# Performance work log

Hardware: AMD Instinct MI355X
Metric: run time of the kernel (lower is better)

Reference implementation:

```python
"""Hybrid bidirectional encoder trunk (DEPTH layers) applied to two request groups with shared weights.

Inputs: x_prompt (BATCH, SEQ, D_MODEL), x_sample (DEC_BATCH, DEC_SEQ, D_MODEL), then the weights.
Outputs: (y_prompt (BATCH, SEQ, D_MODEL), y_sample (DEC_BATCH, DEC_SEQ, D_MODEL)).

Per layer (sandwich RMSNorm around every sub-layer):
  x += 1/2 * post(SwiGLU_1(pre(x)))
  x += post(Mixer(pre(x)))   Mixer = parallel {bidirectional RG-LRU, bidirectional S5, dilated window attention}
  x += 1/2 * post(SwiGLU_2(pre(x)))
"""
import math
import numpy as np
import jax
import jax.numpy as jnp
from jax import lax

D_MODEL = 2048
BATCH = 4
SEQ = 2048
DEPTH = 2
DEC_BATCH = 1
DEC_SEQ = 16384

LRU_WIDTH = D_MODEL // 2
LRU_BLOCKS = 16
LRU_BLOCK_W = LRU_WIDTH // LRU_BLOCKS
LRU_CONV_W = 4
LRU_C = 8.0
S5_WIDTH = D_MODEL // 2
S5_GROUP_CH = 16
S5_GROUPS = S5_WIDTH // S5_GROUP_CH
S5_STATE = 64
HEAD_DIM = 64
ATT_GROUPS = ((128, 1), (512, 4), (2048, 16))
N_ATT_GROUPS = 3
ATT_WIDTH = 3 * D_MODEL // 4
ATT_HEADS = ATT_WIDTH // HEAD_DIM
HEADS_PER_GROUP = ATT_HEADS // N_ATT_GROUPS
ATT_OUT = HEADS_PER_GROUP * HEAD_DIM
Q_BLOCK = 128
REL_BUCKETS = 32
REL_MAX_DIST = 1024
D_FF = 11 * D_MODEL // 4
N_NORMS = 6
N_IN = 2 * LRU_WIDTH + S5_WIDTH + 3 * ATT_WIDTH + 3 * D_MODEL
RMS_EPS = 1e-6
NEG_INF = -1e30


def _t5_buckets(rel):
    half = REL_BUCKETS // 2
    max_exact = half // 2
    sign = (rel > 0).astype(np.int32) * half
    n = np.abs(rel)
    large = max_exact + (np.log(np.maximum(n, 1) / max_exact)
                         / np.log(REL_MAX_DIST / max_exact) * (half - max_exact)).astype(np.int32)
    large = np.minimum(large, half - 1)
    return sign + np.where(n < max_exact, n, large)


def _rmsnorm(x, g):
    x32 = x.astype(jnp.float32)
    y = x32 * lax.rsqrt(jnp.mean(x32 * x32, axis=-1, keepdims=True) + RMS_EPS)
    return (y * g.astype(jnp.float32)).astype(x.dtype)


def _swiglu(h, w1, w3, w2):
    return (jax.nn.silu(h @ w1) * (h @ w3)) @ w2


def _centred_dwconv(x, w, b):
    T = x.shape[1]
    left = LRU_CONV_W // 2
    xp = jnp.pad(x, ((0, 0), (left, LRU_CONV_W - 1 - left), (0, 0)))
    y = b
    for kk in range(LRU_CONV_W):
        y = y + xp[:, kk:kk + T] * w[kk]
    return y


def _linear_combine(e1, e2):
    a1, b1 = e1
    a2, b2 = e2
    return a1 * a2, a2 * b1 + b2


def _complex_combine(e1, e2):
    ar1, ai1, br1, bi1 = e1
    ar2, ai2, br2, bi2 = e2
    return (ar2 * ar1 - ai2 * ai1, ar2 * ai1 + ai2 * ar1,
            ar2 * br1 - ai2 * bi1 + br2, ar2 * bi1 + ai2 * br1 + bi2)


def _rglru_direction(xc, wa, ba, wx, bx, lam, reverse):
    B, T, W = xc.shape
    xb = xc.reshape(B, T, LRU_BLOCKS, LRU_BLOCK_W)
    r = jax.nn.sigmoid(jnp.einsum('btni,nij->btnj', xb, wa).reshape(B, T, W) + ba)
    i = jax.nn.sigmoid(jnp.einsum('btni,nij->btnj', xb, wx).reshape(B, T, W) + bx)
    log_a = -LRU_C * r * jax.nn.softplus(-lam.astype(jnp.float32))
    a = jnp.exp(log_a)
    b = jnp.sqrt(-jnp.expm1(2.0 * log_a)) * (i * xc)
    _, h = lax.associative_scan(_linear_combine, (a, b), axis=1, reverse=reverse)
    return h


def _s5_direction(u, lam_re, lam_im, log_dt, b_re, b_im, c_re, c_im, reverse):
    B, T, _ = u.shape
    lr = lam_re.astype(jnp.float32)
    li = lam_im.astype(jnp.float32)
    dt = jnp.exp(log_dt.astype(jnp.float32))[:, None]
    mag = jnp.exp(lr * dt)
    ar = mag * jnp.cos(li * dt)
    ai = mag * jnp.sin(li * dt)
    den = lr * lr + li * li
    cr = ((ar - 1.0) * lr + ai * li) / den
    ci = (ai * lr - (ar - 1.0) * li) / den
    bbr = cr[..., None] * b_re - ci[..., None] * b_im
    bbi = cr[..., None] * b_im + ci[..., None] * b_re
    ug = u.reshape(B, T, S5_GROUPS, S5_GROUP_CH)
    bur = jnp.einsum('btgc,gpc->btgp', ug, bbr)
    bui = jnp.einsum('btgc,gpc->btgp', ug, bbi)
    arb = jnp.broadcast_to(ar, bur.shape)
    aib = jnp.broadcast_to(ai, bur.shape)
    _, _, xr, xi = lax.associative_scan(_complex_combine, (arb, aib, bur, bui), axis=1, reverse=reverse)
    y = jnp.einsum('btgp,gcp->btgc', xr, c_re) - jnp.einsum('btgp,gcp->btgc', xi, c_im)
    return y.reshape(B, T, S5_WIDTH)


def _dilated_attention(q, k, v, rel_bias):
    B, T, H, Dh = q.shape
    n_blk = T // Q_BLOCK
    q = q * (HEAD_DIM ** -0.5)
    specs = []
    for g, (window, dil) in enumerate(ATT_GROUPS):
        n_side = (window // 2) // dil
        offs = dil * np.arange(-n_side, n_side + 1)
        hs = slice(g * HEADS_PER_GROUP, (g + 1) * HEADS_PER_GROUP)
        bias = rel_bias[_t5_buckets(offs)][:, hs].T.astype(jnp.float32)
        specs.append((offs, bias, q[:, :, hs], k[:, :, hs], v[:, :, hs]))

    def block(i):
        pos = i * Q_BLOCK + jnp.arange(Q_BLOCK)
        outs, lses = [], []
        for offs, bias, qg, kg, vg in specs:
            idx = pos[:, None] + offs[None, :]
            valid = (idx >= 0) & (idx < T)
            idx = jnp.clip(idx, 0, T - 1)
            qb = lax.dynamic_slice_in_dim(qg, i * Q_BLOCK, Q_BLOCK, axis=1)
            kb = jnp.take(kg, idx, axis=1)
            vb = jnp.take(vg, idx, axis=1)
            s = jnp.einsum('bqhd,bqjhd->bhqj', qb, kb).astype(jnp.float32) + bias[None, :, None, :]
            s = jnp.where(valid[None, None], s, NEG_INF)
            lse = jax.nn.logsumexp(s, axis=-1)
            p = jnp.exp(s - lse[..., None])
            outs.append(jnp.einsum('bhqj,bqjhd->bqhd', p, vb.astype(jnp.float32)))
            lses.append(lse)
        wts = jnp.transpose(jax.nn.softmax(jnp.stack(lses, axis=-1), axis=-1), (0, 2, 1, 3))
        o = jnp.sum(jnp.stack(outs, axis=-1) * wts[..., None, :], axis=-1)
        return o.reshape(B, Q_BLOCK, ATT_OUT).astype(q.dtype)

    y = lax.map(block, jnp.arange(n_blk))
    return jnp.transpose(y, (1, 0, 2, 3)).reshape(B, T, ATT_OUT)


def _mixer(h, w_in, conv_w, conv_b, lru_wa, lru_ba, lru_wx, lru_bx, lru_L,
           lam_re, lam_im, log_dt, b_re, b_im, c_re, c_im, s5_d, glu_w, glu_b,
           w_br_lru, w_br_s5, w_br_att, w_out, rel_bias):
    B, T, _ = h.shape
    z = h @ w_in
    cuts = np.cumsum([LRU_WIDTH, LRU_WIDTH, S5_WIDTH, ATT_WIDTH, ATT_WIDTH, ATT_WIDTH, D_MODEL, D_MODEL])
    xl, gl, u, q, k, v, ga, gb, gc = jnp.split(z, [int(c) for c in cuts], axis=-1)
    xc = _centred_dwconv(xl, conv_w, conv_b).astype(jnp.float32)
    y_lru = (_rglru_direction(xc, lru_wa[0], lru_ba[0], lru_wx[0], lru_bx[0], lru_L[0], False)
             + _rglru_direction(xc, lru_wa[1], lru_ba[1], lru_wx[1], lru_bx[1], lru_L[1], True))
    y_lru = y_lru.astype(h.dtype) * jax.nn.gelu(gl)
    u32 = u.astype(jnp.float32)
    y = (_s5_direction(u32, lam_re[0], lam_im[0], log_dt[0], b_re[0], b_im[0], c_re[0], c_im[0], False)
         + _s5_direction(u32, lam_re[1], lam_im[1], log_dt[1], b_re[1], b_im[1], c_re[1], c_im[1], True)
         + s5_d * u32)
    y1 = jax.nn.gelu(y)
    y_s5 = (y1 * jax.nn.sigmoid(y1 @ glu_w + glu_b)).astype(h.dtype)
    y_att = _dilated_attention(q.reshape(B, T, ATT_HEADS, HEAD_DIM), k.reshape(B, T, ATT_HEADS, HEAD_DIM),
                               v.reshape(B, T, ATT_HEADS, HEAD_DIM), rel_bias)
    m = (jax.nn.sigmoid(ga) * (y_lru @ w_br_lru)
         + jax.nn.sigmoid(gb) * (y_s5 @ w_br_s5)
         + jax.nn.sigmoid(gc) * (y_att @ w_br_att))
    return m @ w_out


def _trunk(x, params):
    (norm_g, w_in, lru_conv_w, lru_conv_b, lru_wa, lru_ba, lru_wx, lru_bx, lru_L,
     s5_lam_re, s5_lam_im, s5_log_dt, s5_b_re, s5_b_im, s5_c_re, s5_c_im, s5_d, s5_glu_w, s5_glu_b,
     rel_bias, w_br_lru, w_br_s5, w_br_att, w_out, ffn_w1, ffn_w3, ffn_w2) = params
    for l in range(DEPTH):
        g = norm_g[l]
        h = _rmsnorm(x, g[0])
        x = x + 0.5 * _rmsnorm(_swiglu(h, ffn_w1[l, 0], ffn_w3[l, 0], ffn_w2[l, 0]), g[1])
        h = _rmsnorm(x, g[2])
        mix = _mixer(h, w_in[l], lru_conv_w[l], lru_conv_b[l], lru_wa[l], lru_ba[l], lru_wx[l], lru_bx[l], lru_L[l],
                     s5_lam_re[l], s5_lam_im[l], s5_log_dt[l], s5_b_re[l], s5_b_im[l], s5_c_re[l], s5_c_im[l],
                     s5_d[l], s5_glu_w[l], s5_glu_b[l], w_br_lru[l], w_br_s5[l], w_br_att[l], w_out[l], rel_bias)
        x = x + _rmsnorm(mix, g[3])
        h = _rmsnorm(x, g[4])
        x = x + 0.5 * _rmsnorm(_swiglu(h, ffn_w1[l, 1], ffn_w3[l, 1], ffn_w2[l, 1]), g[5])
    return x


def setup_inputs(seed: int = 0) -> dict:
    key = jax.random.key(seed)
    ks = jax.random.split(key, 32)
    f32 = jnp.float32
    L, D = DEPTH, D_MODEL

    def nrm(k, shape, scale):
        return jax.random.normal(k, shape, f32) * scale

    x_prompt = nrm(ks[0], (BATCH, SEQ, D), 1.0)
    x_sample = nrm(ks[1], (DEC_BATCH, DEC_SEQ, D), 1.0)
    norm_g = 1.0 + nrm(ks[2], (L, N_NORMS, D), 0.02)
    w_in = nrm(ks[3], (L, D, N_IN), D ** -0.5)
    lru_conv_w = nrm(ks[4], (L, LRU_CONV_W, LRU_WIDTH), LRU_CONV_W ** -0.5)
    lru_conv_b = nrm(ks[5], (L, LRU_WIDTH), 0.01)
    lru_wa = nrm(ks[6], (L, 2, LRU_BLOCKS, LRU_BLOCK_W, LRU_BLOCK_W), LRU_BLOCK_W ** -0.5)
    lru_ba = nrm(ks[7], (L, 2, LRU_WIDTH), 0.01)
    lru_wx = nrm(ks[8], (L, 2, LRU_BLOCKS, LRU_BLOCK_W, LRU_BLOCK_W), LRU_BLOCK_W ** -0.5)
    lru_bx = nrm(ks[9], (L, 2, LRU_WIDTH), 0.01)
    a_init = jax.random.uniform(ks[10], (L, 2, LRU_WIDTH), f32, 0.9, 0.999) ** (1.0 / LRU_C)
    lru_L = jnp.log(a_init) - jnp.log1p(-a_init)
    n_idx = jnp.arange(S5_STATE, dtype=f32)
    s5_lam_re = -0.5 + nrm(ks[11], (L, 2, S5_GROUPS, S5_STATE), 0.02)
    s5_lam_im = jnp.pi * n_idx + nrm(ks[12], (L, 2, S5_GROUPS, S5_STATE), 0.02)
    s5_log_dt = jax.random.uniform(ks[13], (L, 2, S5_GROUPS), f32, math.log(1e-3), math.log(1e-1))
    s5_b_re = nrm(ks[14], (L, 2, S5_GROUPS, S5_STATE, S5_GROUP_CH), (2 * S5_GROUP_CH) ** -0.5)
    s5_b_im = nrm(ks[15], (L, 2, S5_GROUPS, S5_STATE, S5_GROUP_CH), (2 * S5_GROUP_CH) ** -0.5)
    s5_c_re = nrm(ks[16], (L, 2, S5_GROUPS, S5_GROUP_CH, S5_STATE), 0.5)
    s5_c_im = nrm(ks[17], (L, 2, S5_GROUPS, S5_GROUP_CH, S5_STATE), 0.5)
    s5_d = nrm(ks[18], (L, S5_WIDTH), 1.0)
    s5_glu_w = nrm(ks[19], (L, S5_WIDTH, S5_WIDTH), S5_WIDTH ** -0.5)
    s5_glu_b = nrm(ks[20], (L, S5_WIDTH), 0.01)
    rel_bias = nrm(ks[21], (REL_BUCKETS, ATT_HEADS), 0.5)
    w_br_lru = nrm(ks[22], (L, LRU_WIDTH, D), LRU_WIDTH ** -0.5)
    w_br_s5 = nrm(ks[23], (L, S5_WIDTH, D), S5_WIDTH ** -0.5)
    w_br_att = nrm(ks[24], (L, ATT_OUT, D), ATT_OUT ** -0.5)
    w_out = nrm(ks[25], (L, D, D), D ** -0.5)
    ffn_w1 = nrm(ks[26], (L, 2, D, D_FF), D ** -0.5)
    ffn_w3 = nrm(ks[27], (L, 2, D, D_FF), D ** -0.5)
    ffn_w2 = nrm(ks[28], (L, 2, D_FF, D), D_FF ** -0.5)
    return {'x_prompt': x_prompt, 'x_sample': x_sample, 'norm_g': norm_g, 'w_in': w_in,
            'lru_conv_w': lru_conv_w, 'lru_conv_b': lru_conv_b, 'lru_wa': lru_wa, 'lru_ba': lru_ba,
            'lru_wx': lru_wx, 'lru_bx': lru_bx, 'lru_L': lru_L,
            's5_lam_re': s5_lam_re, 's5_lam_im': s5_lam_im, 's5_log_dt': s5_log_dt,
            's5_b_re': s5_b_re, 's5_b_im': s5_b_im, 's5_c_re': s5_c_re, 's5_c_im': s5_c_im,
            's5_d': s5_d, 's5_glu_w': s5_glu_w, 's5_glu_b': s5_glu_b, 'rel_bias': rel_bias,
            'w_br_lru': w_br_lru, 'w_br_s5': w_br_s5, 'w_br_att': w_br_att, 'w_out': w_out,
            'ffn_w1': ffn_w1, 'ffn_w3': ffn_w3, 'ffn_w2': ffn_w2}


def reference(x_prompt, x_sample, norm_g, w_in, lru_conv_w, lru_conv_b, lru_wa, lru_ba, lru_wx, lru_bx, lru_L,
              s5_lam_re, s5_lam_im, s5_log_dt, s5_b_re, s5_b_im, s5_c_re, s5_c_im, s5_d, s5_glu_w, s5_glu_b,
              rel_bias, w_br_lru, w_br_s5, w_br_att, w_out, ffn_w1, ffn_w3, ffn_w2):
    params = (norm_g, w_in, lru_conv_w, lru_conv_b, lru_wa, lru_ba, lru_wx, lru_bx, lru_L,
              s5_lam_re, s5_lam_im, s5_log_dt, s5_b_re, s5_b_im, s5_c_re, s5_c_im, s5_d, s5_glu_w, s5_glu_b,
              rel_bias, w_br_lru, w_br_s5, w_br_att, w_out, ffn_w1, ffn_w3, ffn_w2)
    y_prompt = _trunk(x_prompt, params)
    y_sample = _trunk(x_sample, params)
    return (y_prompt, y_sample)
```

## Files before the change

### kernel.hip

```cpp
#include <hip/hip_runtime.h>
#include <hip/hip_cooperative_groups.h>
#include <cstdio>
namespace cg = cooperative_groups;

#ifndef ONE_LAUNCH
#define ONE_LAUNCH 1
#endif

#define LAS __attribute__((address_space(3)))
typedef unsigned short bf16_t;
typedef short bf16x8 __attribute__((ext_vector_type(8)));
typedef float f32x4 __attribute__((ext_vector_type(4)));
typedef unsigned u32x4 __attribute__((ext_vector_type(4)));
typedef unsigned u32x2 __attribute__((ext_vector_type(2)));

constexpr int DM = 2048, MT = 24576, DFF = 5632, NSUB = MT / 16, NCHK = MT / 64;
constexpr float RMS_EPS = 1e-6f;
constexpr int LDS_BYTES = 147456;

constexpr size_t MiB = (size_t)1 << 20;
constexpr size_t SM_G = 0, SM_Y = 8 * MiB, SM_APOW = 24 * MiB, SM_BBAR = 26 * MiB, SM_KD = 27 * MiB, SM_LWT = 29 * MiB,
                 SM_SA = 30 * MiB, SM_SH = 33 * MiB, SM_CIN = 36 * MiB, SM_LSE = 39 * MiB;
constexpr size_t WS_W = 42 * MiB, WS_H = 116 * MiB, WS_BIG = 212 * MiB, WS_END = 908 * MiB;
constexpr size_t B_XL = WS_BIG, B_GL = WS_BIG + 48 * MiB, B_A2 = WS_BIG + 96 * MiB, B_Q = WS_BIG + 192 * MiB, B_K = WS_BIG + 264 * MiB,
                 B_V = WS_BIG + 336 * MiB, B_GA = WS_BIG + 408 * MiB, B_GB = WS_BIG + 504 * MiB, B_GC = WS_BIG + 600 * MiB;
constexpr size_t B_HID = WS_BIG, B_Y = B_GA, B_Y1 = B_K, B_YATT = B_K + 48 * MiB, B_M = B_A2, B_YS5 = WS_H, B_S = WS_H;
constexpr size_t W_13 = 0, W_2 = (size_t)11264 * 2048;
constexpr size_t W_IN = 0, W_GLU = 28311552, W_BRL = 29360128, W_BRS = 31457280, W_BRA = 33554432, W_OUT = 34603008;

struct Params { const float* in[29]; float* out; unsigned char* ws; int ph_lo, ph_hi; };

__device__ const unsigned char BUCKET[3][132] = {
 {11,11,11,11,11,11,11,11,11,11,11,11,11,11,11,10,10,10,10,10,10,10,10,10,10,10,10,10,10,10,10,10,10,10,10,10,10,10,9,9,9,9,9,9,9,9,9,9,9,9,8,8,8,8,8,8,8,7,6,5,4,3,2,1,0,17,18,19,20,21,22,23,24,24,24,24,24,24,24,25,25,25,25,25,25,25,25,25,25,25,25,26,26,26,26,26,26,26,26,26,26,26,26,26,26,26,26,26,26,26,26,26,26,26,27,27,27,27,27,27,27,27,27,27,27,27,27,27,27,0,0,0},
 {13,13,13,13,13,13,13,13,13,13,13,13,13,13,13,13,13,13,13,13,13,13,13,12,12,12,12,12,12,12,12,12,12,12,12,12,12,12,12,12,12,12,11,11,11,11,11,11,11,11,11,11,10,10,10,10,10,10,9,9,9,8,8,4,0,20,24,24,25,25,25,26,26,26,26,26,26,27,27,27,27,27,27,27,27,27,27,28,28,28,28,28,28,28,28,28,28,28,28,28,28,28,28,28,28,28,29,29,29,29,29,29,29,29,29,29,29,29,29,29,29,29,29,29,29,29,29,29,29,0,0,0},
 {15,15,15,15,15,15,15,15,15,15,15,15,15,15,15,15,15,15,15,15,15,15,15,15,15,15,15,15,15,15,14,14,14,14,14,14,14,14,14,14,14,14,14,14,14,13,13,13,13,13,13,13,13,13,12,12,12,12,12,11,11,10,10,9,0,25,26,26,27,27,28,28,28,28,28,29,29,29,29,29,29,29,29,29,30,30,30,30,30,30,30,30,30,30,30,30,30,30,30,31,31,31,31,31,31,31,31,31,31,31,31,31,31,31,31,31,31,31,31,31,31,31,31,31,31,31,31,31,31,0,0,0}};

__device__ __forceinline__ unsigned cvt_pk_bf16(float lo, float hi) { unsigned r; asm("v_cvt_pk_bf16_f32 %0, %1, %2" : "=v"(r) : "v"(lo), "v"(hi)); return r; }
__device__ __forceinline__ bf16_t f2bf(float f) { return (bf16_t)(cvt_pk_bf16(f, 0.f) & 0xffffu); }
__device__ __forceinline__ float bf2f(bf16_t b) { return __uint_as_float(((unsigned)b) << 16); }
__device__ __forceinline__ float bflo(unsigned w) { return __uint_as_float(w << 16); }
__device__ __forceinline__ float bfhi(unsigned w) { return __uint_as_float(w & 0xffff0000u); }
__device__ __forceinline__ float sigm(float x) { return __builtin_amdgcn_rcpf(1.0f + __expf(-x)); }
__device__ __forceinline__ float silu(float x) { return x * sigm(x); }
__device__ __forceinline__ float gelu_t(float x) { return x * sigm(1.5957691216057308f * (x + 0.044715f * x * x * x)); }
__device__ __forceinline__ float wave_sum(float v) {
#pragma unroll
    for (int o = 32; o >= 1; o >>= 1) v += __shfl_xor(v, o);
    return v;
}

__device__ __forceinline__ int ltid() { int t = threadIdx.x; asm volatile("" : "+v"(t)); return t; }
__device__ __forceinline__ int lbid() { int b = blockIdx.x; asm volatile("" : "+s"(b)); return b; }

constexpr int BM = 256, BK = 64, HALF = 128, HTB = HALF * BK * 2, NXCD = 8, WGM = 8;
__device__ __forceinline__ int lds_byte(int r, int c) { const int st = (r >> 4) * 2 + (c >> 5), rr = r & 15, cc = c & 31, ob = rr * 64 + cc * 2; return st * 1024 + (ob ^ (((ob >> 9) & 1) << 5)); }
__device__ __forceinline__ void stage_rc(int b, int& R, int& C) { const int st = b / 1024, sb = b % 1024, swz = sb ^ (((sb >> 9) & 1) << 5); R = (st >> 1) * 16 + swz / 64; C = (st & 1) * 32 + (swz % 64) / 2; }
__device__ __forceinline__ int perm32(int rho) { const int n = rho >> 4, i = rho & 15; return 8 * (i >> 2) + 4 * n + (i & 3); }

struct Unit { int pm, pn, b; };
struct Gemm { const bf16_t* A; const bf16_t* Bt; int lda, ldb, K, nM, nN, nb; size_t sA, sB; };
struct Order {
    int nM, nN, nwg, tot, G, c, nb;
    __device__ void init(const Gemm& g, int G_, int c_) { nM = g.nM; nN = g.nN; nwg = nM * nN; nb = g.nb; tot = nwg * nb; G = G_; c = c_; }
    __device__ bool next(int i, Unit& u) const {
        const long L = (long)i * G + c; if (L >= tot) return false;
        if (nb > 1) { const int b = (int)(L / nwg), rem = (int)(L % nwg); u.b = b; u.pm = rem % nM; u.pn = rem / nM; return true; }
        int wgid = (int)L; { const int q = nwg / NXCD, r = nwg % NXCD, xcd = wgid % NXCD, off = wgid / NXCD; wgid = (xcd < r ? xcd * (q + 1) : r * (q + 1) + (xcd - r) * q) + off; }
        const int nig = WGM * nN, gid = wgid / nig, fm = gid * WGM, gsz = (nM - fm) < WGM ? (nM - fm) : WGM;
        u.pm = fm + ((wgid % nig) % gsz); u.pn = (wgid % nig) / gsz; u.b = 0; return true;
    }
};

template <class Epi>
__device__ __forceinline__ void gemm_phase(LAS unsigned char* lds, const Gemm g, const Epi& E) {
    Order S; S.init(g, (int)gridDim.x, lbid());
    const int tid = ltid(), wid = __builtin_amdgcn_readfirstlane(tid >> 6), lane = tid & 63, wr = wid >> 2, wc = wid & 3, fr = lane & 15, fq = lane >> 4;
    const int K = g.K, nt = K / BK;
    unsigned voffA[2], voffB[2];
#pragma unroll
    for (int i = 0; i < 2; ++i) { int R, C; stage_rc(tid * 16 + i * 8192, R, C); const int Rb = Epi::PERM ? ((R & ~31) + perm32(R & 31)) : R;
        voffA[i] = (unsigned)(R * g.lda + C) * 2u; voffB[i] = (unsigned)(Rb * g.ldb + C) * 2u; }
    const size_t kstep = (size_t)(BK * 2);
    const size_t hstepA = (size_t)HALF * g.lda * 2, hstepB = (size_t)HALF * g.ldb * 2;
    const size_t tstepA = 2 * hstepA, tstepB = 2 * hstepB;
    const unsigned ldsw = (unsigned)wid * 1024u;
    const int aoff = lds_byte(wr * 64 + fr, fq * 8), boff = lds_byte(wc * 32 + fr, fq * 8);
#define PG8_SA(b, h) (((b) * 2 + (h)) * HTB)
#define PG8_SB(b, h) ((4 + (b) * 2 + (h)) * HTB)
#define PG8_STAGE(bufoff, gbase, voff) do { _Pragma("unroll") for (int _i = 0; _i < 2; ++_i) \
        __builtin_amdgcn_global_load_lds((const unsigned*)((const char*)(gbase) + (voff)[_i]), (LAS unsigned*)(lds + (bufoff) + ldsw + _i * 8192), 16, 0, 0); } while (0)
#define PG8_LDA(dst, b, h) do { _Pragma("unroll") for (int m = 0; m < 4; ++m) _Pragma("unroll") for (int k = 0; k < 2; ++k) dst[m][k] = *(const LAS bf16x8*)(lds + PG8_SA(b, h) + aoff + m * 2048 + k * 1024); } while (0)
#define PG8_LDB(dst, b, h) do { _Pragma("unroll") for (int n = 0; n < 2; ++n) _Pragma("unroll") for (int k = 0; k < 2; ++k) dst[n][k] = *(const LAS bf16x8*)(lds + PG8_SB(b, h) + boff + n * 2048 + k * 1024); } while (0)
#define PG8_MMA(ai, bj, At, Bt) do { __builtin_amdgcn_s_setprio(1); _Pragma("unroll") for (int m = 0; m < 4; ++m) _Pragma("unroll") for (int n = 0; n < 2; ++n) _Pragma("unroll") for (int k = 0; k < 2; ++k) \
        acc[ai][bj][m][n] = __builtin_amdgcn_mfma_f32_16x16x32_bf16(Bt[n][k], At[m][k], acc[ai][bj][m][n], 0, 0, 0); __builtin_amdgcn_s_setprio(0); } while (0)
#define PG8_WAIT_V(n) asm volatile("s_waitcnt vmcnt(" #n ")" ::: "memory")
#define PG8_WAIT_L(n) asm volatile("s_waitcnt lgkmcnt(" #n ")" ::: "memory")
#define PG8_BAR __builtin_amdgcn_s_barrier()
#define PG8_SCHED __builtin_amdgcn_sched_barrier(0)
    Unit cur, nxt; int ui = 0;
    if (!S.next(0, cur)) return;
    f32x4 acc[2][2][4][2];
#pragma unroll
    for (int a = 0; a < 2; ++a)
#pragma unroll
        for (int b = 0; b < 2; ++b)
#pragma unroll
            for (int m = 0; m < 4; ++m)
#pragma unroll
                for (int n = 0; n < 2; ++n) acc[a][b][m][n] = (f32x4){0.f, 0.f, 0.f, 0.f};
    bf16x8 At[4][2], B0[2][2], B1[2][2];
    const char* cA = (const char*)(g.A + (size_t)cur.b * g.sA) + (size_t)cur.pm * tstepA; const char* cB = (const char*)(g.Bt + (size_t)cur.b * g.sB) + (size_t)cur.pn * tstepB;
    PG8_STAGE(PG8_SB(0, 0), cB, voffB); PG8_STAGE(PG8_SA(0, 0), cA, voffA); PG8_STAGE(PG8_SB(0, 1), cB + hstepB, voffB); PG8_STAGE(PG8_SA(0, 1), cA + hstepA, voffA);
    if (wr == 1) PG8_BAR;
    PG8_WAIT_V(4); PG8_BAR;
    PG8_STAGE(PG8_SB(1, 0), cB + kstep, voffB); PG8_STAGE(PG8_SA(1, 0), cA + kstep, voffA); PG8_STAGE(PG8_SB(1, 1), cB + hstepB + kstep, voffB);
    PG8_WAIT_V(6); PG8_BAR;
    for (;;) {
        const bool has_next = S.next(ui + 1, nxt);
        const char* nA = has_next ? (const char*)(g.A + (size_t)nxt.b * g.sA) + (size_t)nxt.pm * tstepA : cA; const char* nB = has_next ? (const char*)(g.Bt + (size_t)nxt.b * g.sB) + (size_t)nxt.pn * tstepB : cB;
        for (int t = 0; t < nt; t += 2) {
            const bool last = (t == nt - 2);
            const char* a1 = cA + (size_t)(t + 1) * kstep;
            const char* a2 = last ? nA : cA + (size_t)(t + 2) * kstep; const char* b2 = last ? nB : cB + (size_t)(t + 2) * kstep;
            const char* a3 = a2 + kstep; const char* b3 = b2 + kstep;
            PG8_LDB(B0, 0, 0); PG8_SCHED; PG8_LDA(At, 0, 0); PG8_STAGE(PG8_SA(1, 1), a1 + hstepA, voffA);
            PG8_WAIT_L(8); PG8_BAR; PG8_WAIT_L(0); PG8_MMA(0, 0, At, B0); PG8_BAR; PG8_SCHED;
            PG8_LDB(B1, 0, 1); PG8_STAGE(PG8_SB(0, 0), b2, voffB);
            PG8_BAR; PG8_WAIT_L(0); PG8_MMA(0, 1, At, B1); PG8_BAR;
            PG8_LDA(At, 0, 1); PG8_STAGE(PG8_SA(0, 0), a2, voffA);
            PG8_BAR; PG8_WAIT_L(0); PG8_MMA(1, 0, At, B0); PG8_BAR; PG8_SCHED;
            PG8_STAGE(PG8_SB(0, 1), b2 + hstepB, voffB);
            PG8_WAIT_V(6); PG8_BAR; PG8_MMA(1, 1, At, B1); PG8_BAR;
            PG8_LDB(B0, 1, 0); PG8_SCHED; PG8_LDA(At, 1, 0); PG8_STAGE(PG8_SA(0, 1), a2 + hstepA, voffA);
            PG8_WAIT_L(8); PG8_BAR; PG8_WAIT_L(0); PG8_MMA(0, 0, At, B0); PG8_BAR; PG8_SCHED;
            PG8_LDB(B1, 1, 1); PG8_STAGE(PG8_SB(1, 0), b3, voffB);
            PG8_BAR; PG8_WAIT_L(0); PG8_MMA(0, 1, At, B1); PG8_BAR;
            PG8_LDA(At, 1, 1); PG8_STAGE(PG8_SA(1, 0), a3, voffA);
            PG8_BAR; PG8_WAIT_L(0); PG8_MMA(1, 0, At, B0); PG8_BAR; PG8_SCHED;
            PG8_STAGE(PG8_SB(1, 1), b3 + hstepB, voffB);
            PG8_WAIT_V(6); PG8_BAR; PG8_MMA(1, 1, At, B1); PG8_BAR;
        }
        E(acc, cur, wr, wc, fr, fq);
        if (!has_next) break;
#pragma unroll
        for (int a = 0; a < 2; ++a)
#pragma unroll
            for (int b = 0; b < 2; ++b)
#pragma unroll
                for (int m = 0; m < 4; ++m)
#pragma unroll
                    for (int n = 0; n < 2; ++n) acc[a][b][m][n] = (f32x4){0.f, 0.f, 0.f, 0.f};
        cur = nxt; cA = nA; cB = nB; ++ui;
    }
    PG8_WAIT_V(0);
    if (wr == 0) PG8_BAR;
    PG8_BAR;
#undef PG8_SA
#undef PG8_SB
#undef PG8_STAGE
#undef PG8_LDA
#undef PG8_LDB
#undef PG8_MMA
#undef PG8_WAIT_V
#undef PG8_WAIT_L
#undef PG8_BAR
#undef PG8_SCHED
}

typedef const f32x4 (&AccRef)[2][2][4][2];
__device__ __forceinline__ u32x4 pack8(f32x4 v0, f32x4 v1) { u32x4 w; w.x = cvt_pk_bf16(v0[0], v0[1]); w.y = cvt_pk_bf16(v0[2], v0[3]); w.z = cvt_pk_bf16(v1[0], v1[1]); w.w = cvt_pk_bf16(v1[2], v1[3]); return w; }
__device__ __forceinline__ void unpack8(u32x4 w, f32x4& v0, f32x4& v1) { v0 = (f32x4){bflo(w.x), bfhi(w.x), bflo(w.y), bfhi(w.y)}; v1 = (f32x4){bflo(w.z), bfhi(w.z), bflo(w.w), bfhi(w.w)}; }

struct EpiSwiglu {
    static constexpr bool PERM = true; bf16_t* O;
    __device__ __forceinline__ void operator()(AccRef acc, const Unit& u, int wr, int wc, int fr, int fq) const {
        const int row0 = u.pm * BM + wr * 64 + fr, col = u.pn * 128 + wc * 32 + 8 * fq;
#pragma unroll
        for (int ai = 0; ai < 2; ++ai)
#pragma unroll
            for (int m = 0; m < 4; ++m) {
                f32x4 v0, v1;
#pragma unroll
                for (int j = 0; j < 4; ++j) { v0[j] = silu(acc[ai][0][m][0][j]) * acc[ai][1][m][0][j]; v1[j] = silu(acc[ai][0][m][1][j]) * acc[ai][1][m][1][j]; }
                *(u32x4*)(O + (size_t)(row0 + ai * HALF + m * 16) * DFF + col) = pack8(v0, v1);
            }
    }
};
struct EpiBf16 {
    static constexpr bool PERM = true; bf16_t* O; int ldc;
    __device__ __forceinline__ void operator()(AccRef acc, const Unit& u, int wr, int wc, int fr, int fq) const {
        const int row0 = u.pm * BM + wr * 64 + fr, col0 = u.pn * BM + wc * 32 + 8 * fq;
#pragma unroll
        for (int ai = 0; ai < 2; ++ai)
#pragma unroll
            for (int m = 0; m < 4; ++m)
#pragma unroll
                for (int bj = 0; bj < 2; ++bj)
                    *(u32x4*)(O + (size_t)(row0 + ai * HALF + m * 16) * ldc + col0 + bj * HALF) = pack8(acc[ai][bj][m][0], acc[ai][bj][m][1]);
    }
};
struct EpiWin {
    static constexpr bool PERM = true; unsigned char* ws;
    __device__ __forceinline__ void operator()(AccRef acc, const Unit& u, int wr, int wc, int fr, int fq) const {
        const int pn = u.pn; int act, ld, cb; size_t base;
        if (pn < 4) { act = 0; ld = 1024; cb = pn * 256; base = B_XL; }
        else if (pn < 8) { act = 1; ld = 1024; cb = (pn - 4) * 256; base = B_GL; }
        else if (pn < 12) { act = 2; ld = 0; cb = (pn - 8) * 256; base = B_A2; }
        else if (pn < 18) { act = 3; ld = 1536; cb = (pn - 12) * 256; base = B_Q; }
        else if (pn < 24) { act = 0; ld = 1536; cb = (pn - 18) * 256; base = B_K; }
        else if (pn < 30) { act = 0; ld = 1536; cb = (pn - 24) * 256; base = B_V; }
        else if (pn < 38) { act = 4; ld = 2048; cb = (pn - 30) * 256; base = B_GA; }
        else if (pn < 46) { act = 4; ld = 2048; cb = (pn - 38) * 256; base = B_GB; }
        else { act = 4; ld = 2048; cb = (pn - 46) * 256; base = B_GC; }
        bf16_t* O = (bf16_t*)(ws + base);
        const int row0 = u.pm * BM + wr * 64 + fr, col0 = cb + wc * 32 + 8 * fq;
#pragma unroll
        for (int ai = 0; ai < 2; ++ai)
#pragma unroll
            for (int m = 0; m < 4; ++m)
#pragma unroll
                for (int bj = 0; bj < 2; ++bj) {
                    const int row = row0 + ai * HALF + m * 16, col = col0 + bj * HALF;
                    f32x4 v0 = acc[ai][bj][m][0], v1 = acc[ai][bj][m][1];
                    if (act == 1) {
#pragma unroll
                        for (int j = 0; j < 4; ++j) { v0[j] = gelu_t(v0[j]); v1[j] = gelu_t(v1[j]); } }
                    else if (act == 3) { v0 *= 0.125f; v1 *= 0.125f; }
                    else if (act == 4) {
#pragma unroll
                        for (int j = 0; j < 4; ++j) { v0[j] = sigm(v0[j]); v1[j] = sigm(v1[j]); } }
                    size_t off;
                    if (act == 2) off = ((size_t)(col >> 4) * NSUB + (row >> 4)) * 512 + (row & 15) * 16 + (col & 15);
                    else off = (size_t)row * ld + col;
                    *(u32x4*)(O + off) = pack8(v0, v1);
                }
    }
};
struct EpiS {
    static constexpr bool PERM = false; float* S;
    __device__ __forceinline__ void operator()(AccRef acc, const Unit& u, int wr, int wc, int fr, int fq) const {
        const int row0 = u.pm * BM + wr * 64 + fr, col0 = wc * 32 + 4 * fq;
        float* base = S + (size_t)u.b * NSUB * 256;
#pragma unroll
        for (int ai = 0; ai < 2; ++ai)
#pragma unroll
            for (int m = 0; m < 4; ++m)
#pragma unroll
                for (int bj = 0; bj < 2; ++bj)
#pragma unroll
                    for (int n = 0; n < 2; ++n)
                        *(f32x4*)(base + (size_t)(row0 + ai * HALF + m * 16) * 256 + col0 + bj * HALF + n * 16) = acc[ai][bj][m][n];
    }
};
struct EpiY {
    static constexpr bool PERM = true; bf16_t* Y1;
    __device__ __forceinline__ void operator()(AccRef acc, const Unit& u, int wr, int wc, int fr, int fq) const {
        const int row0 = u.pm * BM + wr * 64 + fr, n0 = wc * 32 + 8 * fq;
#pragma unroll
        for (int ai = 0; ai < 2; ++ai)
#pragma unroll
            for (int m = 0; m < 4; ++m)
#pragma unroll
                for (int bj = 0; bj < 2; ++bj) {
                    const int j = row0 + ai * HALF + m * 16, nn = n0 + bj * HALF, tok = j * 16 + (nn >> 4);
                    f32x4 v0 = acc[ai][bj][m][0], v1 = acc[ai][bj][m][1];
#pragma unroll
                    for (int q = 0; q < 4; ++q) { v0[q] = gelu_t(v0[q]); v1[q] = gelu_t(v1[q]); }
                    *(u32x4*)(Y1 + (size_t)tok * 1024 + u.b * 16 + (nn & 15)) = pack8(v0, v1);
                }
    }
};
struct EpiGlu {
    static constexpr bool PERM = true; const bf16_t* Y1; bf16_t* O; const float* bias;
    __device__ __forceinline__ void operator()(AccRef acc, const Unit& u, int wr, int wc, int fr, int fq) const {
        const int row0 = u.pm * BM + wr * 64 + fr, col0 = u.pn * BM + wc * 32 + 8 * fq;
#pragma unroll
        for (int bj = 0; bj < 2; ++bj) {
            const int col = col0 + bj * HALF;
            const f32x4 b0 = *(const f32x4*)(bias + col), b1 = *(const f32x4*)(bias + col + 4);
#pragma unroll
            for (int ai = 0; ai < 2; ++ai)
#pragma unroll
                for (int m = 0; m < 4; ++m) {
                    const size_t off = (size_t)(row0 + ai * HALF + m * 16) * 1024 + col;
                    f32x4 y0, y1v; unpack8(*(const u32x4*)(Y1 + off), y0, y1v);
                    f32x4 v0 = acc[ai][bj][m][0] + b0, v1 = acc[ai][bj][m][1] + b1;
#pragma unroll
                    for (int q = 0; q < 4; ++q) { v0[q] = y0[q] * sigm(v0[q]); v1[q] = y1v[q] * sigm(v1[q]); }
                    *(u32x4*)(O + off) = pack8(v0, v1);
                }
        }
    }
};
template <bool FIRST> struct EpiMerge {
    static constexpr bool PERM = true; const bf16_t* Gt; bf16_t* Mo;
    __device__ __forceinline__ void operator()(AccRef acc, const Unit& u, int wr, int wc, int fr, int fq) const {
        const int row0 = u.pm * BM + wr * 64 + fr, col0 = u.pn * BM + wc * 32 + 8 * fq;
#pragma unroll
        for (int ai = 0; ai < 2; ++ai)
#pragma unroll
            for (int m = 0; m < 4; ++m)
#pragma unroll
                for (int bj = 0; bj < 2; ++bj) {
                    const size_t off = (size_t)(row0 + ai * HALF + m * 16) * 2048 + col0 + bj * HALF;
                    f32x4 g0, g1; unpack8(*(const u32x4*)(Gt + off), g0, g1);
                    f32x4 v0 = g0 * acc[ai][bj][m][0], v1 = g1 * acc[ai][bj][m][1];
                    if (!FIRST) { f32x4 p0, p1; unpack8(*(const u32x4*)(Mo + off), p0, p1); v0 += p0; v1 += p1; }
                    *(u32x4*)(Mo + off) = pack8(v0, v1);
                }
    }
};

__device__ void cvt_job(unsigned char* shm, const float* src, bf16_t* dst, int K, int N, int mode) {
    bf16_t* T = (bf16_t*)shm;
    const int tid = ltid(), bid = lbid(), nkt = K / 64, nnt = N / 256, tot = nkt * nnt;
    for (int t = bid; t < tot; t += gridDim.x) {
        const int nti = t % nnt, kt = t / nnt;
        { const int k = tid >> 3, n8 = (tid & 7) * 8;
          const float* s = src + (size_t)(kt * 64 + k) * N + nti * 256 + n8;
          f32x4 v[8];
#pragma unroll
          for (int q = 0; q < 4; ++q) { v[2 * q] = *(const f32x4*)(s + q * 64); v[2 * q + 1] = *(const f32x4*)(s + q * 64 + 4); }
#pragma unroll
          for (int q = 0; q < 4; ++q)
#pragma unroll
              for (int j = 0; j < 4; ++j) { T[(q * 64 + n8 + j) * 72 + k] = f2bf(v[2 * q][j]); T[(q * 64 + n8 + 4 + j) * 72 + k] = f2bf(v[2 * q + 1][j]); } }
        __syncthreads();
#pragma unroll
        for (int q = 0; q < 4; ++q) { const int n = q * 64 + (tid >> 3), k8 = (tid & 7) * 8; const int nn = nti * 256 + n;
          const int drow = mode == 0 ? nn : ((nn >> 7) * 256 + (nn & 127) + (mode == 2 ? 128 : 0));
          *(u32x4*)(dst + (size_t)drow * K + kt * 64 + k8) = *(const u32x4*)(T + n * 72 + k8); }
        __syncthreads();
    }
}
__device__ void cvt_ffn(const Params& p, unsigned char* shm, int l, int sub) {
    bf16_t* W = (bf16_t*)(p.ws + WS_W); const size_t wo = (size_t)(l * 2 + sub) * DM * DFF;
    cvt_job(shm, p.in[26] + wo, W + W_13, DM, DFF, 1);
    cvt_job(shm, p.in[27] + wo, W + W_13, DM, DFF, 2);
    cvt_job(shm, p.in[28] + wo, W + W_2, DFF, DM, 0);
}
__device__ void cvt_mixer(const Params& p, unsigned char* shm, int l) {
    bf16_t* W = (bf16_t*)(p.ws + WS_W);
    cvt_job(shm, p.in[3] + (size_t)l * DM * 13824, W + W_IN, DM, 13824, 0);
    cvt_job(shm, p.in[19] + (size_t)l * 1024 * 1024, W + W_GLU, 1024, 1024, 0);
    cvt_job(shm, p.in[22] + (size_t)l * 1024 * DM, W + W_BRL, 1024, DM, 0);
    cvt_job(shm, p.in[23] + (size_t)l * 1024 * DM, W + W_BRS, 1024, DM, 0);
    cvt_job(shm, p.in[24] + (size_t)l * 512 * DM, W + W_BRA, 512, DM, 0);
    cvt_job(shm, p.in[25] + (size_t)l * DM * DM, W + W_OUT, DM, DM, 0);
}

__device__ void norm_rows(const Params& p, bool first, const bf16_t* y, float scale, const float* gpost, const float* gpre, bf16_t* h) {
    const int tid = ltid(), bid = lbid(), lane = tid & 63, wid = tid >> 6;
    for (int row = bid * 8 + wid; row < MT; row += gridDim.x * 8) {
        const float* xr = first ? (row < 8192 ? p.in[0] + (size_t)row * DM : p.in[1] + (size_t)(row - 8192) * DM) : p.out + (size_t)row * DM;
        f32x4 xv[8];
#pragma unroll
        for (int c = 0; c < 8; ++c) xv[c] = *(const f32x4*)(xr + (c * 64 + lane) * 4);
        if (y) {
            f32x4 yv[8]; float ss = 0.f;
#pragma unroll
            for (int c = 0; c < 8; ++c) { const u32x2 w = *(const u32x2*)(y + (size_t)row * DM + (c * 64 + lane) * 4);
                yv[c] = (f32x4){bflo(w.x), bfhi(w.x), bflo(w.y), bfhi(w.y)}; ss += yv[c][0] * yv[c][0] + yv[c][1] * yv[c][1] + yv[c][2] * yv[c][2] + yv[c][3] * yv[c][3]; }
            ss = wave_sum(ss);
            const float rs = rsqrtf(ss * (1.0f / DM) + RMS_EPS) * scale;
#pragma unroll
            for (int c = 0; c < 8; ++c) { const f32x4 gp = *(const f32x4*)(gpost + (c * 64 + lane) * 4); xv[c] += yv[c] * gp * rs; }
        }
        if (y || first) {
#pragma unroll
            for (int c = 0; c < 8; ++c) *(f32x4*)(p.out + (size_t)row * DM + (c * 64 + lane) * 4) = xv[c];
        }
        if (gpre) {
            float ss = 0.f;
#pragma unroll
            for (int c = 0; c < 8; ++c) ss += xv[c][0] * xv[c][0] + xv[c][1] * xv[c][1] + xv[c][2] * xv[c][2] + xv[c][3] * xv[c][3];
            ss = wave_sum(ss);
            const float rs = rsqrtf(ss * (1.0f / DM) + RMS_EPS);
#pragma unroll
            for (int c = 0; c < 8; ++c) { const f32x4 gp = *(const f32x4*)(gpre + (c * 64 + lane) * 4); const f32x4 v = xv[c] * gp * rs;
                u32x2 w; w.x = cvt_pk_bf16(v[0], v[1]); w.y = cvt_pk_bf16(v[2], v[3]); *(u32x2*)(h + (size_t)row * DM + (c * 64 + lane) * 4) = w; }
        }
    }
}

__device__ void s5_stage1(const Params& p, int l) {
    float2* Apow = (float2*)(p.ws + SM_APOW); float2* Bbar = (float2*)(p.ws + SM_BBAR);
    for (int idx = lbid() * 512 + ltid(); idx < 8192; idx += gridDim.x * 512) {
        const float lr = p.in[11][l * 8192 + idx], li = p.in[12][l * 8192 + idx], dt = expf(p.in[13][l * 128 + (idx >> 6)]);
        float ar = 1.f, ai = 0.f;
        for (int k = 0; k < 18; ++k) { const float mag = expf((float)k * lr * dt); float s, c; sincosf((float)k * li * dt, &s, &c); Apow[idx * 18 + k] = make_float2(mag * c, mag * s); if (k == 1) { ar = mag * c; ai = mag * s; } }
        const float den = lr * lr + li * li, cr = ((ar - 1.0f) * lr + ai * li) / den, ci = (ai * lr - (ar - 1.0f) * li) / den;
        for (int c = 0; c < 16; ++c) { const float br = p.in[14][(size_t)l * 131072 + idx * 16 + c], bi = p.in[15][(size_t)l * 131072 + idx * 16 + c];
            Bbar[idx * 16 + c] = make_float2(cr * br - ci * bi, cr * bi + ci * br); }
    }
}
__device__ void s5_stage2(const Params& p, int l) {
    const float2* Apow = (const float2*)(p.ws + SM_APOW); const float2* Bbar = (const float2*)(p.ws + SM_BBAR);
    float* Kd = (float*)(p.ws + SM_KD); bf16_t* Gm = (bf16_t*)(p.ws + SM_G); bf16_t* Ym = (bf16_t*)(p.ws + SM_Y); bf16_t* LWT = (bf16_t*)(p.ws + SM_LWT);
    const float* cre = p.in[16] + (size_t)l * 131072; const float* cim = p.in[17] + (size_t)l * 131072;
    const int gs = gridDim.x * 512, t0 = lbid() * 512 + ltid();
    for (int o = t0; o < 524288; o += gs) {
        const int c2 = o & 15, c = (o >> 4) & 15, k = (o >> 8) & 15, dg = o >> 12;
        float acc = 0.f;
        for (int pp = 0; pp < 64; ++pp) { const int sidx = dg * 64 + pp; const float2 A = Apow[sidx * 18 + k], Bb = Bbar[sidx * 16 + c2];
            const float Cr = cre[(dg * 16 + c) * 64 + pp], Ci = cim[(dg * 16 + c) * 64 + pp];
            const float abr = A.x * Bb.x - A.y * Bb.y, abi = A.x * Bb.y + A.y * Bb.x; acc += Cr * abr - Ci * abi; }
        Kd[o] = acc;
    }
    for (int o = t0; o < 64 * 65536; o += gs) {
        const int kk = o & 255, n = (o >> 8) & 255, g = o >> 16;
        { const int d = n >> 7, ri = (n >> 6) & 1, pp = n & 63, s = kk >> 4, c2 = kk & 15, e = d == 0 ? 15 - s : s; const int sidx = (d * 64 + g) * 64 + pp;
          const float2 A = Apow[sidx * 18 + e], Bb = Bbar[sidx * 16 + c2];
          Gm[o] = f2bf(ri ? A.x * Bb.y + A.y * Bb.x : A.x * Bb.x - A.y * Bb.y); }
        { const int tau = n >> 4, c = n & 15, d = kk >> 7, ri = (kk >> 6) & 1, pp = kk & 63, e = d == 0 ? tau + 1 : 16 - tau; const int sidx = (d * 64 + g) * 64 + pp;
          const float2 A = Apow[sidx * 18 + e]; const float Cr = cre[((d * 64 + g) * 16 + c) * 64 + pp], Ci = cim[((d * 64 + g) * 16 + c) * 64 + pp];
          Ym[((size_t)g * 256 + n) * 512 + 256 + kk] = f2bf(ri ? -(Cr * A.y + Ci * A.x) : Cr * A.x - Ci * A.y); }
    }
    for (int o = t0; o < 262144; o += gs) {
        const int i = o & 63, j = (o >> 6) & 63, n = (o >> 12) & 15, gate = (o >> 16) & 1, d = o >> 17;
        const float* src = gate ? p.in[8] : p.in[6];
        LWT[o] = f2bf(src[(size_t)((l * 2 + d) * 16 + n) * 4096 + i * 64 + j]);
    }
}
__device__ void s5_stage3(const Params& p, int l) {
    const float* Kd = (const float*)(p.ws + SM_KD); bf16_t* Ym = (bf16_t*)(p.ws + SM_Y); const float* Dk = p.in[18] + l * 1024;
    for (int o = lbid() * 512 + ltid(); o < 64 * 65536; o += gridDim.x * 512) {
        const int kk = o & 255, n = (o >> 8) & 255, g = o >> 16, s = kk >> 4, c2 = kk & 15, tau = n >> 4, c = n & 15;
        float v = 0.f;
        if (s <= tau) v += Kd[((0 * 64 + g) * 16 + (tau - s)) * 256 + c * 16 + c2];
        if (s >= tau) v += Kd[((1 * 64 + g) * 16 + (s - tau)) * 256 + c * 16 + c2];
        if (s == tau && c == c2) v += Dk[g * 16 + c];
        Ym[((size_t)g * 256 + n) * 512 + kk] = f2bf(v);
    }
}
__device__ void s5_bscan(const Params& p, unsigned char* shm) {
    const float2* Apow = (const float2*)(p.ws + SM_APOW); const float* S = (const float*)(p.ws + B_S); bf16_t* A2 = (bf16_t*)(p.ws + B_A2);
    float2* Es = (float2*)shm;
    const int tid = ltid();
    for (int it = lbid(); it < 192; it += gridDim.x) {
        const bool lng = it < 128;
        const int pp = tid & 63, g = lng ? it >> 1 : it - 128, d = lng ? (it & 1) : ((tid >> 6) & 1), seg = lng ? tid >> 6 : 0, seq = lng ? 4 : tid >> 7;
        const int j0 = lng ? 512 + seg * 128 : seq * 128;
        const float2 A16 = Apow[((d * 64 + g) * 64 + pp) * 18 + 16];
        const float* Sg = S + (size_t)g * NSUB * 256 + d * 128 + pp; bf16_t* Xg = A2 + (size_t)g * NSUB * 512 + 256 + d * 128 + pp;
        float xr = 0.f, xi = 0.f;
        if (lng) {
            for (int jb = 0; jb < 128; jb += 16) {
                float sr[16], si[16];
#pragma unroll
                for (int u = 0; u < 16; ++u) { const int j = d ? (j0 + 127 - (jb + u)) : (j0 + jb + u); sr[u] = Sg[(size_t)j * 256]; si[u] = Sg[(size_t)j * 256 + 64]; }
#pragma unroll
                for (int u = 0; u < 16; ++u) { const float nr = A16.x * xr - A16.y * xi + sr[u], ni = A16.x * xi + A16.y * xr + si[u]; xr = nr; xi = ni; }
            }
            Es[seg * 64 + pp] = make_float2(xr, xi);
            float2 Ab = A16;
#pragma unroll
            for (int q = 0; q < 7; ++q) Ab = make_float2(Ab.x * Ab.x - Ab.y * Ab.y, 2.0f * Ab.x * Ab.y);
            __syncthreads();
            xr = 0.f; xi = 0.f;
            for (int q = 0; q < 8; ++q) { const int sq = d ? 7 - q : q; const bool use = d ? (sq > seg) : (sq < seg);
                if (use) { const float2 E = Es[sq * 64 + pp]; const float nr = Ab.x * xr - Ab.y * xi + E.x, ni = Ab.x * xi + Ab.y * xr + E.y; xr = nr; xi = ni; } }
        }
        for (int jb = 0; jb < 128; jb += 16) {
            float sr[16], si[16];
#pragma unroll
            for (int u = 0; u < 16; ++u) { const int j = d ? (j0 + 127 - (jb + u)) : (j0 + jb + u); sr[u] = Sg[(size_t)j * 256]; si[u] = Sg[(size_t)j * 256 + 64]; }
#pragma unroll
            for (int u = 0; u < 16; ++u) { const int j = d ? (j0 + 127 - (jb + u)) : (j0 + jb + u);
                Xg[(size_t)j * 512] = f2bf(xr); Xg[(size_t)j * 512 + 64] = f2bf(xi);
                const float nr = A16.x * xr - A16.y * xi + sr[u], ni = A16.x * xi + A16.y * xr + si[u]; xr = nr; xi = ni; }
        }
        __syncthreads();
    }
}

template <int PASS>
__device__ void lru_items(const Params& p, unsigned char* shm, int l) {
    bf16_t* xraw = (bf16_t*)shm;
    float* xcf = (float*)(shm + 8704);
    bf16_t* xcb = (bf16_t*)(shm + 25344);
    bf16_t* wt = (bf16_t*)(shm + 34560);
    float* As = (float*)(shm + 71424);
    float* Bs = (float*)(shm + 104192);
    float* Pq = (float*)(shm + 136960);
    float* Hq = (float*)(shm + 139008);
    const bf16_t* XL = (const bf16_t*)(p.ws + B_XL); bf16_t* GL = (bf16_t*)(p.ws + B_GL); const bf16_t* LWT = (const bf16_t*)(p.ws + SM_LWT);
    float* SA = (float*)(p.ws + SM_SA); float* SH = (float*)(p.ws + SM_SH); const float* CIN = (const float*)(p.ws + SM_CIN);
    const float* cw = p.in[4] + l * 4096; const float* cbias = p.in[5] + l * 1024;
    const int tid = ltid(), lane = tid & 63, w = tid >> 6, fr = lane & 15, fq = lane >> 4;
    for (int it = lbid(); it < NCHK * 16; it += gridDim.x) {
        const int ck = it >> 4, n = it & 15, t0 = ck * 64;
        const int s_start = t0 < 8192 ? (t0 & ~2047) : 8192, s_end = t0 < 8192 ? s_start + 2048 : MT;
        for (int e = tid; e < 67 * 8; e += 512) { const int row = e >> 3, c8 = e & 7, tok = t0 - 2 + row;
            u32x4 v = (u32x4){0u, 0u, 0u, 0u}; if (tok >= s_start && tok < s_end) v = *(const u32x4*)(XL + (size_t)tok * 1024 + n * 64 + c8 * 8);
            *(u32x4*)(xraw + row * 64 + c8 * 8) = v; }
#pragma unroll
        for (int i = 0; i < 4; ++i) { const int e = tid + 512 * i, mtx = e >> 9, rem = e & 511, j = rem >> 3, c8 = rem & 7;
            *(u32x4*)(wt + (mtx * 64 + j) * 72 + c8 * 8) = *(const u32x4*)(LWT + ((size_t)(mtx * 16 + n) * 64 + j) * 64 + c8 * 8); }
        __syncthreads();
        { const int j = tid & 63, ch = n * 64 + j; const float c0 = cw[ch], c1 = cw[1024 + ch], c2 = cw[2048 + ch], c3 = cw[3072 + ch], cb = cbias[ch];
#pragma unroll
          for (int i = 0; i < 8; ++i) { const int t = (tid >> 6) + 8 * i;
              const float v = cb + bf2f(xraw[t * 64 + j]) * c0 + bf2f(xraw[(t + 1) * 64 + j]) * c1 + bf2f(xraw[(t + 2) * 64 + j]) * c2 + bf2f(xraw[(t + 3) * 64 + j]) * c3;
              xcf[t * 65 + j] = v; xcb[t * 72 + j] = f2bf(v); } }
        __syncthreads();
        { const int d = w >> 2, tt = w & 3;
          const bf16x8 a0 = *(const bf16x8*)(xcb + (tt * 16 + fr) * 72 + fq * 8), a1 = *(const bf16x8*)(xcb + (tt * 16 + fr) * 72 + 32 + fq * 8);
#pragma unroll
          for (int jt = 0; jt < 4; ++jt) {
              f32x4 accr = (f32x4){0.f, 0.f, 0.f, 0.f}, acci = (f32x4){0.f, 0.f, 0.f, 0.f};
              const bf16_t* wr_ = wt + ((d * 2 + 0) * 64 + jt * 16 + fr) * 72 + fq * 8; const bf16_t* wi_ = wt + ((d * 2 + 1) * 64 + jt * 16 + fr) * 72 + fq * 8;
              accr = __builtin_amdgcn_mfma_f32_16x16x32_bf16(a0, *(const bf16x8*)wr_, accr, 0, 0, 0);
              accr = __builtin_amdgcn_mfma_f32_16x16x32_bf16(a1, *(const bf16x8*)(wr_ + 32), accr, 0, 0, 0);
              acci = __builtin_amdgcn_mfma_f32_16x16x32_bf16(a0, *(const bf16x8*)wi_, acci, 0, 0, 0);
              acci = __builtin_amdgcn_mfma_f32_16x16x32_bf16(a1, *(const bf16x8*)(wi_ + 32), acci, 0, 0, 0);
              const int j = jt * 16 + fr, ch = n * 64 + j; const int pi = (l * 2 + d) * 1024 + ch;
              const float ba = p.in[7][pi], bx = p.in[9][pi], sp = -8.0f * log1pf(__expf(-p.in[10][pi]));
#pragma unroll
              for (int i = 0; i < 4; ++i) { const int t = tt * 16 + fq * 4 + i;
                  const float r = sigm(accr[i] + ba), ig = sigm(acci[i] + bx), a = __expf(r * sp);
                  As[(d * 64 + t) * 64 + j] = a;
                  Bs[(d * 64 + t) * 64 + j] = sqrtf(fmaxf(1.0f - a * a, 0.f)) * ig * xcf[t * 65 + j]; }
          } }
        __syncthreads();
        {
            const int seg = tid >> 7, d = (tid >> 6) & 1, j = tid & 63, ch = n * 64 + j; const size_t so = (size_t)(ck * 2 + d) * 1024 + ch;
            float h = 0.f, P = 1.f;
#pragma unroll
            for (int s = 0; s < 16; ++s) { const int st = seg * 16 + s, t = d ? 63 - st : st; const float a = As[(d * 64 + t) * 64 + j]; h = a * h + Bs[(d * 64 + t) * 64 + j]; P *= a; }
            Pq[seg * 128 + (tid & 127)] = P; Hq[seg * 128 + (tid & 127)] = h;
            __syncthreads();
            if (PASS == 0) {
                if (tid < 128) { float hh = Hq[tid], PP = Pq[tid];
#pragma unroll
                    for (int q = 1; q < 4; ++q) { const float pq = Pq[q * 128 + tid]; hh = pq * hh + Hq[q * 128 + tid]; PP *= pq; }
                    SA[so] = PP; SH[so] = hh; }
            } else {
                float c = CIN[so];
#pragma unroll
                for (int q = 0; q < 3; ++q) if (q < seg) c = Pq[q * 128 + (tid & 127)] * c + Hq[q * 128 + (tid & 127)];
#pragma unroll
                for (int s = 0; s < 16; ++s) { const int st = seg * 16 + s, t = d ? 63 - st : st; c = As[(d * 64 + t) * 64 + j] * c + Bs[(d * 64 + t) * 64 + j]; Bs[(d * 64 + t) * 64 + j] = c; }
                __syncthreads();
                const int t = tid >> 3, c8 = tid & 7; const size_t go = (size_t)(t0 + t) * 1024 + n * 64 + c8 * 8;
                f32x4 g0, g1; unpack8(*(const u32x4*)(GL + go), g0, g1);
                const f32x4 f0 = *(const f32x4*)(Bs + t * 64 + c8 * 8), f1 = *(const f32x4*)(Bs + t * 64 + c8 * 8 + 4), r0 = *(const f32x4*)(Bs + (64 + t) * 64 + c8 * 8), r1 = *(const f32x4*)(Bs + (64 + t) * 64 + c8 * 8 + 4);
                *(u32x4*)(GL + go) = pack8((f0 + r0) * g0, (f1 + r1) * g1);
            }
        }
        __syncthreads();
    }
}
__device__ void lru_carry(const Params& p) {
    const float* SA = (const float*)(p.ws + SM_SA); const float* SH = (const float*)(p.ws + SM_SH); float* CIN = (float*)(p.ws + SM_CIN);
    const int tid_ = ltid();
    for (int it = lbid(); it < 20; it += gridDim.x) {
        const int c = it * 512 + tid_, ch = c & 1023, d = (c >> 10) & 1, seq = c >> 11;
        const int k0 = seq < 4 ? seq * 32 : 128, nk = seq < 4 ? 32 : 256;
        float carry = 0.f;
        for (int kb = 0; kb < nk; kb += 8) {
            float a[8], h[8];
#pragma unroll
            for (int u = 0; u < 8; ++u) { const int k = d ? (k0 + nk - 1 - (kb + u)) : (k0 + kb + u); a[u] = SA[(size_t)(k * 2 + d) * 1024 + ch]; h[u] = SH[(size_t)(k * 2 + d) * 1024 + ch]; }
#pragma unroll
            for (int u = 0; u < 8; ++u) { const int k = d ? (k0 + nk - 1 - (kb + u)) : (k0 + kb + u); CIN[(size_t)(k * 2 + d) * 1024 + ch] = carry; carry = a[u] * carry + h[u]; }
        }
    }
}

__device__ void attn_items(const Params& p, unsigned char* shm) {
    bf16_t* Ks = (bf16_t*)shm;
    bf16_t* Vt = (bf16_t*)(shm + 36864);
    bf16_t* Ps = (bf16_t*)(shm + 72704);
    float* bs = (float*)(shm + 115712);
    bf16_t* Qb = (bf16_t*)(p.ws + B_Q); const bf16_t* Kb = (const bf16_t*)(p.ws + B_K); const bf16_t* Vb = (const bf16_t*)(p.ws + B_V);
    float* LSE = (float*)(p.ws + SM_LSE);
    const int tid = ltid(), lane = tid & 63, w = tid >> 6, fr = lane & 15, fq = lane >> 4;
    for (int it = lbid(); it < 24 * 192; it += gridDim.x) {
        const int hd = it / 192, qt = it % 192;
        int seq_start, T, lt; if (qt < 64) { seq_start = (qt >> 4) * 2048; T = 2048; lt = qt & 15; } else { seq_start = 8192; T = 16384; lt = qt - 64; }
        const int g = hd >> 3, dil = g == 0 ? 1 : (g == 1 ? 4 : 16), n_lat = T / dil, tpr = n_lat >> 7, r = lt / tpr, q0 = (lt % tpr) << 7;
        for (int e = tid; e < 2176; e += 512) { const int kk = e >> 3, c8 = e & 7, lat = q0 - 64 + kk; const bool ok = kk < 256 && lat >= 0 && lat < n_lat;
            u32x4 kv = (u32x4){0u, 0u, 0u, 0u}, vv = (u32x4){0u, 0u, 0u, 0u};
            if (ok) { const size_t go = (size_t)(seq_start + r + dil * lat) * 1536 + hd * 64 + c8 * 8; kv = *(const u32x4*)(Kb + go); vv = *(const u32x4*)(Vb + go); }
            if (kk < 256) *(u32x4*)(Ks + kk * 72 + c8 * 8) = kv;
#pragma unroll
            for (int j = 0; j < 8; ++j) Vt[(c8 * 8 + j) * 280 + kk] = (bf16_t)((vv[j >> 1] >> ((j & 1) * 16)) & 0xffffu); }
        if (tid < 129) bs[tid] = p.in[21][(int)BUCKET[g][tid] * 24 + hd];
        __syncthreads();
        const size_t qo = (size_t)(seq_start + r + dil * (q0 + 16 * w + fr)) * 1536 + hd * 64;
        const bf16x8 aq0 = *(const bf16x8*)(Qb + qo + fq * 8), aq1 = *(const bf16x8*)(Qb + qo + 32 + fq * 8);
        f32x4 s[9];
#pragma unroll
        for (int kt = 0; kt < 9; ++kt) { const bf16_t* kr = Ks + (16 * w + 16 * kt + fr) * 72 + fq * 8;
            f32x4 a = (f32x4){0.f, 0.f, 0.f, 0.f};
            a = __builtin_amdgcn_mfma_f32_16x16x32_bf16(aq0, *(const bf16x8*)kr, a, 0, 0, 0);
            a = __builtin_amdgcn_mfma_f32_16x16x32_bf16(aq1, *(const bf16x8*)(kr + 32), a, 0, 0, 0); s[kt] = a; }
        float mx[4], ls[4];
#pragma unroll
        for (int i = 0; i < 4; ++i) { const int qi = fq * 4 + i; float m = -3.0e38f;
#pragma unroll
            for (int kt = 0; kt < 9; ++kt) { const int rel = 16 * kt + fr - 64 - qi, klat = q0 - 64 + 16 * w + 16 * kt + fr;
                const bool ok = rel >= -64 && rel <= 64 && klat >= 0 && klat < n_lat; const int bi = min(max(rel + 64, 0), 128);
                const float v = ok ? s[kt][i] + bs[bi] : -1.0e30f; s[kt][i] = v; m = fmaxf(m, v); }
            m = fmaxf(m, __shfl_xor(m, 1)); m = fmaxf(m, __shfl_xor(m, 2)); m = fmaxf(m, __shfl_xor(m, 4)); m = fmaxf(m, __shfl_xor(m, 8));
            float sum = 0.f;
#pragma unroll
            for (int kt = 0; kt < 9; ++kt) { const float pv = __expf(s[kt][i] - m); s[kt][i] = pv; sum += pv; }
            sum += __shfl_xor(sum, 1); sum += __shfl_xor(sum, 2); sum += __shfl_xor(sum, 4); sum += __shfl_xor(sum, 8);
            mx[i] = m; ls[i] = sum; }
        bf16_t* Pw = Ps + w * 16 * 168;
#pragma unroll
        for (int i = 0; i < 4; ++i) {
#pragma unroll
            for (int kt = 0; kt < 9; ++kt) Pw[(fq * 4 + i) * 168 + 16 * kt + fr] = f2bf(s[kt][i]);
            Pw[(fq * 4 + i) * 168 + 144 + fr] = 0; }
        __syncthreads();
        f32x4 o[4];
#pragma unroll
        for (int nt = 0; nt < 4; ++nt) o[nt] = (f32x4){0.f, 0.f, 0.f, 0.f};
#pragma unroll
        for (int ks = 0; ks < 5; ++ks) { const bf16x8 ap = *(const bf16x8*)(Pw + fr * 168 + ks * 32 + fq * 8);
#pragma unroll
            for (int nt = 0; nt < 4; ++nt) o[nt] = __builtin_amdgcn_mfma_f32_16x16x32_bf16(ap, *(const bf16x8*)(Vt + (nt * 16 + fr) * 280 + 16 * w + ks * 32 + fq * 8), o[nt], 0, 0, 0); }
#pragma unroll
        for (int i = 0; i < 4; ++i) { const float inv = 1.0f / ls[i]; const int tok = seq_start + r + dil * (q0 + 16 * w + fq * 4 + i);
#pragma unroll
            for (int nt = 0; nt < 4; ++nt) Qb[(size_t)tok * 1536 + hd * 64 + nt * 16 + fr] = f2bf(o[nt][i] * inv);
            if (fr == 0) LSE[(size_t)tok * 24 + hd] = mx[i] + __logf(ls[i]); }
        __syncthreads();
    }
}
__device__ void attn_combine(const Params& p) {
    const bf16_t* Ab = (const bf16_t*)(p.ws + B_Q); const float* LSE = (const float*)(p.ws + SM_LSE); bf16_t* YA = (bf16_t*)(p.ws + B_YATT);
    for (int e = lbid() * 512 + ltid(); e < MT * 64; e += gridDim.x * 512) {
        const int tok = e >> 6, h = (e >> 3) & 7, c8 = e & 7;
        const float l0 = LSE[(size_t)tok * 24 + h], l1 = LSE[(size_t)tok * 24 + 8 + h], l2 = LSE[(size_t)tok * 24 + 16 + h];
        const float m = fmaxf(l0, fmaxf(l1, l2)); float w0 = __expf(l0 - m), w1 = __expf(l1 - m), w2 = __expf(l2 - m); const float inv = 1.0f / (w0 + w1 + w2); w0 *= inv; w1 *= inv; w2 *= inv;
        f32x4 a0, a1, b0, b1, c0, c1;
        unpack8(*(const u32x4*)(Ab + (size_t)tok * 1536 + h * 64 + c8 * 8), a0, a1);
        unpack8(*(const u32x4*)(Ab + (size_t)tok * 1536 + (8 + h) * 64 + c8 * 8), b0, b1);
        unpack8(*(const u32x4*)(Ab + (size_t)tok * 1536 + (16 + h) * 64 + c8 * 8), c0, c1);
        *(u32x4*)(YA + (size_t)tok * 512 + h * 64 + c8 * 8) = pack8(a0 * w0 + b0 * w1 + c0 * w2, a1 * w0 + b1 * w1 + c1 * w2);
    }
}

__device__ __forceinline__ Gemm mk_gemm(const bf16_t* A, int lda, const bf16_t* Bt, int ldb, int K, int nM, int nN, int nb = 1, size_t sA = 0, size_t sB = 0) {
    Gemm g; g.A = A; g.Bt = Bt; g.lda = lda; g.ldb = ldb; g.K = K; g.nM = nM; g.nN = nN; g.nb = nb; g.sA = sA; g.sB = sB; return g; }

__global__ __launch_bounds__(512, 2) void mega(Params p) {
    extern __shared__ __attribute__((aligned(16))) unsigned char shm[];
    LAS unsigned char* lds = (LAS unsigned char*)shm;
    cg::grid_group grid = cg::this_grid();
#pragma nounroll
    for (int ph = p.ph_lo; ph < p.ph_hi; ++ph) {
        unsigned char* ws = p.ws; asm volatile("" : "+s"(ws));
        const int l = ph == 0 ? 0 : (ph - 1) / 14, kind = ph == 0 ? 0 : (ph - 1) % 14 + 1;
        bf16_t* W = (bf16_t*)(ws + WS_W); bf16_t* H = (bf16_t*)(ws + WS_H);
        bf16_t* HID = (bf16_t*)(ws + B_HID); bf16_t* Y = (bf16_t*)(ws + B_Y); bf16_t* A2 = (bf16_t*)(ws + B_A2);
        bf16_t* Y1 = (bf16_t*)(ws + B_Y1); bf16_t* YS5 = (bf16_t*)(ws + B_YS5); bf16_t* Mb = (bf16_t*)(ws + B_M);
        const float* ng = p.in[2]; const float* gl_ = ng + l * 6 * DM;
#ifdef PROBE_MASK
        for (int rep = 0, reps = ((PROBE_MASK >> kind) & 1) ? 2 : 1; rep < reps; ++rep)
#endif
        switch (kind) {
        case 0:
            cvt_ffn(p, shm, 0, 0); s5_stage1(p, 0);
            norm_rows(p, true, nullptr, 0.f, nullptr, ng, H);
            break;
        case 1: case 12: {
            if (kind == 1) s5_stage2(p, l);
            __syncthreads();
            EpiSwiglu e; e.O = HID; gemm_phase(lds, mk_gemm(H, DM, W + W_13, DM, DM, MT / 256, 44), e);
        } break;
        case 2: case 13: {
            if (kind == 2) s5_stage3(p, l);
            __syncthreads();
            EpiBf16 e; e.O = Y; e.ldc = DM; gemm_phase(lds, mk_gemm(HID, DFF, W + W_2, DFF, DFF, MT / 256, 8), e);
        } break;
        case 3:
            cvt_mixer(p, shm, l);
            norm_rows(p, false, Y, 0.5f, gl_ + 1 * DM, gl_ + 2 * DM, H);
            break;
        case 4: {
            EpiWin e; e.ws = ws; gemm_phase(lds, mk_gemm(H, DM, W + W_IN, DM, DM, MT / 256, 54), e);
        } break;
        case 5: {
            { EpiS e; e.S = (float*)(ws + B_S); gemm_phase(lds, mk_gemm(A2, 512, (const bf16_t*)(ws + SM_G), 256, 256, NSUB / 256, 1, 64, (size_t)NSUB * 512, 65536), e); }
            __syncthreads();
            lru_items<0>(p, shm, l);
            attn_items(p, shm);
        } break;
        case 6:
            lru_carry(p); s5_bscan(p, shm); attn_combine(p);
            break;
        case 7: {
            { EpiY e; e.Y1 = Y1; gemm_phase(lds, mk_gemm(A2, 512, (const bf16_t*)(ws + SM_Y), 512, 512, NSUB / 256, 1, 64, (size_t)NSUB * 512, 131072), e); }
            __syncthreads();
            lru_items<1>(p, shm, l);
        } break;
        case 8: {
            EpiGlu e; e.Y1 = Y1; e.O = YS5; e.bias = p.in[20] + l * 1024; gemm_phase(lds, mk_gemm(Y1, 1024, W + W_GLU, 1024, 1024, MT / 256, 4), e);
        } break;
        case 9: {
            { EpiMerge<true> e; e.Gt = (const bf16_t*)(ws + B_GA); e.Mo = Mb; gemm_phase(lds, mk_gemm((const bf16_t*)(ws + B_GL), 1024, W + W_BRL, 1024, 1024, MT / 256, 8), e); }
            { EpiMerge<false> e; e.Gt = (const bf16_t*)(ws + B_GB); e.Mo = Mb; gemm_phase(lds, mk_gemm(YS5, 1024, W + W_BRS, 1024, 1024, MT / 256, 8), e); }
            { EpiMerge<false> e; e.Gt = (const bf16_t*)(ws + B_GC); e.Mo = Mb; gemm_phase(lds, mk_gemm((const bf16_t*)(ws + B_YATT), 512, W + W_BRA, 512, 512, MT / 256, 8), e); }
        } break;
        case 10: {
            EpiBf16 e; e.O = Y; e.ldc = DM; gemm_phase(lds, mk_gemm(Mb, DM, W + W_OUT, DM, DM, MT / 256, 8), e);
        } break;
        case 11:
            cvt_ffn(p, shm, l, 1);
            norm_rows(p, false, Y, 1.0f, gl_ + 3 * DM, gl_ + 4 * DM, H);
            break;
        default:
            if (l == 0) { cvt_ffn(p, shm, 1, 0); s5_stage1(p, 1); }
            norm_rows(p, false, Y, 0.5f, gl_ + 5 * DM, l == 0 ? ng + 6 * DM : nullptr, H);
            break;
        }
        if (ph + 1 < p.ph_hi) grid.sync();
    }
}
constexpr int N_PHASES = 1 + 2 * 14;

extern "C" void kernel_launch(void* const* d_in, const int* in_sizes, int n_in, void* d_out, int out_size, void* d_ws, size_t ws_size, hipStream_t stream) {
    static int grid = 0;
    if (grid == 0) {
        if (n_in != 29 || ws_size < WS_END) { fprintf(stderr, "kernel_launch: need 29 inputs and %zu bytes of workspace (got %d, %zu)\n", (size_t)WS_END, n_in, ws_size); grid = -1; return; }
        if (hipFuncSetAttribute((const void*)mega, hipFuncAttributeMaxDynamicSharedMemorySize, LDS_BYTES) != hipSuccess) { fprintf(stderr, "hipFuncSetAttribute failed\n"); grid = -1; return; }
        int dev = 0, cus = 0, per_cu = 0;
        (void)hipGetDevice(&dev); (void)hipDeviceGetAttribute(&cus, hipDeviceAttributeMultiprocessorCount, dev);
        (void)hipOccupancyMaxActiveBlocksPerMultiprocessor(&per_cu, (const void*)mega, 512, LDS_BYTES);
        if (per_cu < 1) per_cu = 1;
        (void)hipGetLastError();
        grid = cus * 1;
    }
    if (grid < 0) return;
    Params p{};
    for (int i = 0; i < 29; ++i) p.in[i] = (const float*)d_in[i];
    p.out = (float*)d_out; p.ws = (unsigned char*)d_ws;
#if ONE_LAUNCH
    p.ph_lo = 0; p.ph_hi = N_PHASES;
    void* args[] = {&p};
    hipError_t e = hipLaunchCooperativeKernel((void*)mega, dim3(grid), dim3(512), args, LDS_BYTES, stream);
    if (e != hipSuccess) fprintf(stderr, "cooperative launch failed: %s (grid %d)\n", hipGetErrorString(e), grid);
#else
    for (int ph = 0; ph < N_PHASES; ++ph) { p.ph_lo = ph; p.ph_hi = ph + 1; hipLaunchKernelGGL(mega, dim3(grid), dim3(512), LDS_BYTES, stream, p); }
#endif
}
```

Measured before the change: 12.71 ms.

## Fold RMSNorm gains into weights, pipeline attention loads, add hierarchical XCD barrier

The pre-norm gains are folded into the bf16 weight conversion, and the per-row rsqrt is applied in the GEMM epilogues. The residual stream stays in bf16 workspace instead of fp32 output, and S5 stages move into other phases. Attention prefetches the next tile's K/V/Q into registers, swizzles the transposed V in LDS and stages the output through LDS. Grid-wide cooperative syncs are replaced by a two-level per-XCD atomic barrier with a timeout. The residual now carries bf16 rounding, and the custom barrier adds correctness risk in exchange for lower sync and memory cost.

```diff
diff --git a/kernel.hip b/kernel.hip
--- a/kernel.hip
+++ b/kernel.hip
@@ -3,6 +3,10 @@
 #include <cstdio>
 namespace cg = cooperative_groups;
 
+#ifndef PROBE2
+#define PROBE2 0
+#endif
+#define PREP(bit) for (int _r = 0; _r < (((PROBE2 >> (bit)) & 1) ? 2 : 1); ++_r)
 #ifndef ONE_LAUNCH
 #define ONE_LAUNCH 1
 #endif
@@ -20,11 +24,12 @@
 
 constexpr size_t MiB = (size_t)1 << 20;
 constexpr size_t SM_G = 0, SM_Y = 8 * MiB, SM_APOW = 24 * MiB, SM_BBAR = 26 * MiB, SM_KD = 27 * MiB, SM_LWT = 29 * MiB,
-                 SM_SA = 30 * MiB, SM_SH = 33 * MiB, SM_CIN = 36 * MiB, SM_LSE = 39 * MiB;
+                 SM_SA = 30 * MiB, SM_SH = 33 * MiB, SM_CIN = 36 * MiB, SM_LSE = 39 * MiB, SM_RS = 41 * MiB + 512 * 1024, SM_BAR = 41 * MiB + 768 * 1024;
 constexpr size_t WS_W = 42 * MiB, WS_H = 116 * MiB, WS_BIG = 212 * MiB, WS_END = 908 * MiB;
 constexpr size_t B_XL = WS_BIG, B_GL = WS_BIG + 48 * MiB, B_A2 = WS_BIG + 96 * MiB, B_Q = WS_BIG + 192 * MiB, B_K = WS_BIG + 264 * MiB,
                  B_V = WS_BIG + 336 * MiB, B_GA = WS_BIG + 408 * MiB, B_GB = WS_BIG + 504 * MiB, B_GC = WS_BIG + 600 * MiB;
-constexpr size_t B_HID = WS_BIG, B_Y = B_GA, B_Y1 = B_K, B_YATT = B_K + 48 * MiB, B_M = B_A2, B_YS5 = WS_H, B_S = WS_H;
+constexpr size_t B_HID = WS_BIG, B_Y = B_GA, B_Y1 = B_K, B_YATT = B_K + 48 * MiB, B_M = B_A2;
+constexpr size_t O_S = 0, O_YS5 = 96 * MiB;
 constexpr size_t W_13 = 0, W_2 = (size_t)11264 * 2048;
 constexpr size_t W_IN = 0, W_GLU = 28311552, W_BRL = 29360128, W_BRS = 31457280, W_BRA = 33554432, W_OUT = 34603008;
 
@@ -172,16 +177,16 @@
 __device__ __forceinline__ void unpack8(u32x4 w, f32x4& v0, f32x4& v1) { v0 = (f32x4){bflo(w.x), bfhi(w.x), bflo(w.y), bfhi(w.y)}; v1 = (f32x4){bflo(w.z), bfhi(w.z), bflo(w.w), bfhi(w.w)}; }
 
 struct EpiSwiglu {
-    static constexpr bool PERM = true; bf16_t* O;
+    static constexpr bool PERM = true; bf16_t* O; const float* rs;
     __device__ __forceinline__ void operator()(AccRef acc, const Unit& u, int wr, int wc, int fr, int fq) const {
         const int row0 = u.pm * BM + wr * 64 + fr, col = u.pn * 128 + wc * 32 + 8 * fq;
 #pragma unroll
         for (int ai = 0; ai < 2; ++ai)
 #pragma unroll
             for (int m = 0; m < 4; ++m) {
-                f32x4 v0, v1;
-#pragma unroll
-                for (int j = 0; j < 4; ++j) { v0[j] = silu(acc[ai][0][m][0][j]) * acc[ai][1][m][0][j]; v1[j] = silu(acc[ai][0][m][1][j]) * acc[ai][1][m][1][j]; }
+                f32x4 v0, v1; const float r = rs[row0 + ai * HALF + m * 16];
+#pragma unroll
+                for (int j = 0; j < 4; ++j) { v0[j] = silu(acc[ai][0][m][0][j] * r) * (acc[ai][1][m][0][j] * r); v1[j] = silu(acc[ai][0][m][1][j] * r) * (acc[ai][1][m][1][j] * r); }
                 *(u32x4*)(O + (size_t)(row0 + ai * HALF + m * 16) * DFF + col) = pack8(v0, v1);
             }
     }
@@ -200,7 +205,7 @@
     }
 };
 struct EpiWin {
-    static constexpr bool PERM = true; unsigned char* ws;
+    static constexpr bool PERM = true; unsigned char* ws; const float* rs;
     __device__ __forceinline__ void operator()(AccRef acc, const Unit& u, int wr, int wc, int fr, int fq) const {
         const int pn = u.pn; int act, ld, cb; size_t base;
         if (pn < 4) { act = 0; ld = 1024; cb = pn * 256; base = B_XL; }
@@ -221,7 +226,7 @@
 #pragma unroll
                 for (int bj = 0; bj < 2; ++bj) {
                     const int row = row0 + ai * HALF + m * 16, col = col0 + bj * HALF;
-                    f32x4 v0 = acc[ai][bj][m][0], v1 = acc[ai][bj][m][1];
+                    const float r = rs[row]; f32x4 v0 = acc[ai][bj][m][0] * r, v1 = acc[ai][bj][m][1] * r;
                     if (act == 1) {
 #pragma unroll
                         for (int j = 0; j < 4; ++j) { v0[j] = gelu_t(v0[j]); v1[j] = gelu_t(v1[j]); } }
@@ -311,20 +316,20 @@
     }
 };
 
-__device__ void cvt_job(unsigned char* shm, const float* src, bf16_t* dst, int K, int N, int mode) {
+__device__ void cvt_job(unsigned char* shm, const float* src, bf16_t* dst, int K, int N, int mode, const float* kscale = nullptr) {
     bf16_t* T = (bf16_t*)shm;
     const int tid = ltid(), bid = lbid(), nkt = K / 64, nnt = N / 256, tot = nkt * nnt;
     for (int t = bid; t < tot; t += gridDim.x) {
         const int nti = t % nnt, kt = t / nnt;
         { const int k = tid >> 3, n8 = (tid & 7) * 8;
-          const float* s = src + (size_t)(kt * 64 + k) * N + nti * 256 + n8;
+          const float* s = src + (size_t)(kt * 64 + k) * N + nti * 256 + n8; const float ks = kscale ? kscale[kt * 64 + k] : 1.0f;
           f32x4 v[8];
 #pragma unroll
           for (int q = 0; q < 4; ++q) { v[2 * q] = *(const f32x4*)(s + q * 64); v[2 * q + 1] = *(const f32x4*)(s + q * 64 + 4); }
 #pragma unroll
           for (int q = 0; q < 4; ++q)
 #pragma unroll
-              for (int j = 0; j < 4; ++j) { T[(q * 64 + n8 + j) * 72 + k] = f2bf(v[2 * q][j]); T[(q * 64 + n8 + 4 + j) * 72 + k] = f2bf(v[2 * q + 1][j]); } }
+              for (int j = 0; j < 4; ++j) { T[(q * 64 + n8 + j) * 72 + k] = f2bf(v[2 * q][j] * ks); T[(q * 64 + n8 + 4 + j) * 72 + k] = f2bf(v[2 * q + 1][j] * ks); } }
         __syncthreads();
 #pragma unroll
         for (int q = 0; q < 4; ++q) { const int n = q * 64 + (tid >> 3), k8 = (tid & 7) * 8; const int nn = nti * 256 + n;
@@ -335,13 +340,14 @@
 }
 __device__ void cvt_ffn(const Params& p, unsigned char* shm, int l, int sub) {
     bf16_t* W = (bf16_t*)(p.ws + WS_W); const size_t wo = (size_t)(l * 2 + sub) * DM * DFF;
-    cvt_job(shm, p.in[26] + wo, W + W_13, DM, DFF, 1);
-    cvt_job(shm, p.in[27] + wo, W + W_13, DM, DFF, 2);
+    const float* gk = p.in[2] + (l * 6 + (sub ? 4 : 0)) * DM;
+    cvt_job(shm, p.in[26] + wo, W + W_13, DM, DFF, 1, gk);
+    cvt_job(shm, p.in[27] + wo, W + W_13, DM, DFF, 2, gk);
     cvt_job(shm, p.in[28] + wo, W + W_2, DFF, DM, 0);
 }
 __device__ void cvt_mixer(const Params& p, unsigned char* shm, int l) {
     bf16_t* W = (bf16_t*)(p.ws + WS_W);
-    cvt_job(shm, p.in[3] + (size_t)l * DM * 13824, W + W_IN, DM, 13824, 0);
+    cvt_job(shm, p.in[3] + (size_t)l * DM * 13824, W + W_IN, DM, 13824, 0, p.in[2] + (l * 6 + 2) * DM);
     cvt_job(shm, p.in[19] + (size_t)l * 1024 * 1024, W + W_GLU, 1024, 1024, 0);
     cvt_job(shm, p.in[22] + (size_t)l * 1024 * DM, W + W_BRL, 1024, DM, 0);
     cvt_job(shm, p.in[23] + (size_t)l * 1024 * DM, W + W_BRS, 1024, DM, 0);
@@ -349,36 +355,38 @@
     cvt_job(shm, p.in[25] + (size_t)l * DM * DM, W + W_OUT, DM, DM, 0);
 }
 
-__device__ void norm_rows(const Params& p, bool first, const bf16_t* y, float scale, const float* gpost, const float* gpre, bf16_t* h) {
+__device__ void norm_rows(const Params& p, int mode, float scale, const float* gpost) {
     const int tid = ltid(), bid = lbid(), lane = tid & 63, wid = tid >> 6;
+    bf16_t* X = (bf16_t*)(p.ws + WS_H); const bf16_t* Y = (const bf16_t*)(p.ws + B_Y); float* RS = (float*)(p.ws + SM_RS);
     for (int row = bid * 8 + wid; row < MT; row += gridDim.x * 8) {
-        const float* xr = first ? (row < 8192 ? p.in[0] + (size_t)row * DM : p.in[1] + (size_t)(row - 8192) * DM) : p.out + (size_t)row * DM;
         f32x4 xv[8];
-#pragma unroll
-        for (int c = 0; c < 8; ++c) xv[c] = *(const f32x4*)(xr + (c * 64 + lane) * 4);
-        if (y) {
+        if (mode == 0) {
+            const float* xr = row < 8192 ? p.in[0] + (size_t)row * DM : p.in[1] + (size_t)(row - 8192) * DM;
+#pragma unroll
+            for (int c = 0; c < 4; ++c) { xv[2 * c] = *(const f32x4*)(xr + (c * 64 + lane) * 8); xv[2 * c + 1] = *(const f32x4*)(xr + (c * 64 + lane) * 8 + 4); }
+        } else {
             f32x4 yv[8]; float ss = 0.f;
 #pragma unroll
-            for (int c = 0; c < 8; ++c) { const u32x2 w = *(const u32x2*)(y + (size_t)row * DM + (c * 64 + lane) * 4);
-                yv[c] = (f32x4){bflo(w.x), bfhi(w.x), bflo(w.y), bfhi(w.y)}; ss += yv[c][0] * yv[c][0] + yv[c][1] * yv[c][1] + yv[c][2] * yv[c][2] + yv[c][3] * yv[c][3]; }
+            for (int c = 0; c < 4; ++c) { unpack8(*(const u32x4*)(X + (size_t)row * DM + (c * 64 + lane) * 8), xv[2 * c], xv[2 * c + 1]); unpack8(*(const u32x4*)(Y + (size_t)row * DM + (c * 64 + lane) * 8), yv[2 * c], yv[2 * c + 1]); }
+#pragma unroll
+            for (int c = 0; c < 8; ++c) ss += yv[c][0] * yv[c][0] + yv[c][1] * yv[c][1] + yv[c][2] * yv[c][2] + yv[c][3] * yv[c][3];
             ss = wave_sum(ss);
             const float rs = rsqrtf(ss * (1.0f / DM) + RMS_EPS) * scale;
 #pragma unroll
-            for (int c = 0; c < 8; ++c) { const f32x4 gp = *(const f32x4*)(gpost + (c * 64 + lane) * 4); xv[c] += yv[c] * gp * rs; }
-        }
-        if (y || first) {
-#pragma unroll
-            for (int c = 0; c < 8; ++c) *(f32x4*)(p.out + (size_t)row * DM + (c * 64 + lane) * 4) = xv[c];
-        }
-        if (gpre) {
+            for (int c = 0; c < 4; ++c) { const f32x4 g0 = *(const f32x4*)(gpost + (c * 64 + lane) * 8), g1 = *(const f32x4*)(gpost + (c * 64 + lane) * 8 + 4);
+                xv[2 * c] += yv[2 * c] * g0 * rs; xv[2 * c + 1] += yv[2 * c + 1] * g1 * rs; }
+        }
+        if (mode == 2) {
+#pragma unroll
+            for (int c = 0; c < 4; ++c) { *(f32x4*)(p.out + (size_t)row * DM + (c * 64 + lane) * 8) = xv[2 * c]; *(f32x4*)(p.out + (size_t)row * DM + (c * 64 + lane) * 8 + 4) = xv[2 * c + 1]; }
+        } else {
             float ss = 0.f;
 #pragma unroll
             for (int c = 0; c < 8; ++c) ss += xv[c][0] * xv[c][0] + xv[c][1] * xv[c][1] + xv[c][2] * xv[c][2] + xv[c][3] * xv[c][3];
             ss = wave_sum(ss);
-            const float rs = rsqrtf(ss * (1.0f / DM) + RMS_EPS);
-#pragma unroll
-            for (int c = 0; c < 8; ++c) { const f32x4 gp = *(const f32x4*)(gpre + (c * 64 + lane) * 4); const f32x4 v = xv[c] * gp * rs;
-                u32x2 w; w.x = cvt_pk_bf16(v[0], v[1]); w.y = cvt_pk_bf16(v[2], v[3]); *(u32x2*)(h + (size_t)row * DM + (c * 64 + lane) * 4) = w; }
+#pragma unroll
+            for (int c = 0; c < 4; ++c) *(u32x4*)(X + (size_t)row * DM + (c * 64 + lane) * 8) = pack8(xv[2 * c], xv[2 * c + 1]);
+            if (lane == 0) RS[row] = rsqrtf(ss * (1.0f / DM) + RMS_EPS);
         }
     }
 }
@@ -434,7 +442,7 @@
     }
 }
 __device__ void s5_bscan(const Params& p, unsigned char* shm) {
-    const float2* Apow = (const float2*)(p.ws + SM_APOW); const float* S = (const float*)(p.ws + B_S); bf16_t* A2 = (bf16_t*)(p.ws + B_A2);
+    const float2* Apow = (const float2*)(p.ws + SM_APOW); const float* S = (const float*)((const unsigned char*)p.out + O_S); bf16_t* A2 = (bf16_t*)(p.ws + B_A2);
     float2* Es = (float2*)shm;
     const int tid = ltid();
     for (int it = lbid(); it < 192; it += gridDim.x) {
@@ -568,28 +576,43 @@
     }
 }
 
+struct AttnGeom { int hd, seq_start, dil, n_lat, r, q0; };
+__device__ __forceinline__ AttnGeom attn_geom(int it) {
+    AttnGeom G; G.hd = it / 192; const int qt = it % 192;
+    int T, lt; if (qt < 64) { G.seq_start = (qt >> 4) * 2048; T = 2048; lt = qt & 15; } else { G.seq_start = 8192; T = 16384; lt = qt - 64; }
+    const int g = G.hd >> 3; G.dil = g == 0 ? 1 : (g == 1 ? 4 : 16); G.n_lat = T / G.dil; const int tpr = G.n_lat >> 7; G.r = lt / tpr; G.q0 = (lt % tpr) << 7; return G;
+}
 __device__ void attn_items(const Params& p, unsigned char* shm) {
     bf16_t* Ks = (bf16_t*)shm;
     bf16_t* Vt = (bf16_t*)(shm + 36864);
-    bf16_t* Ps = (bf16_t*)(shm + 72704);
-    float* bs = (float*)(shm + 115712);
+    bf16_t* Ps = (bf16_t*)(shm + 77824);
+    float* BT = (float*)(shm + 120832);
     bf16_t* Qb = (bf16_t*)(p.ws + B_Q); const bf16_t* Kb = (const bf16_t*)(p.ws + B_K); const bf16_t* Vb = (const bf16_t*)(p.ws + B_V);
     float* LSE = (float*)(p.ws + SM_LSE);
-    const int tid = ltid(), lane = tid & 63, w = tid >> 6, fr = lane & 15, fq = lane >> 4;
-    for (int it = lbid(); it < 24 * 192; it += gridDim.x) {
-        const int hd = it / 192, qt = it % 192;
-        int seq_start, T, lt; if (qt < 64) { seq_start = (qt >> 4) * 2048; T = 2048; lt = qt & 15; } else { seq_start = 8192; T = 16384; lt = qt - 64; }
-        const int g = hd >> 3, dil = g == 0 ? 1 : (g == 1 ? 4 : 16), n_lat = T / dil, tpr = n_lat >> 7, r = lt / tpr, q0 = (lt % tpr) << 7;
-        for (int e = tid; e < 2176; e += 512) { const int kk = e >> 3, c8 = e & 7, lat = q0 - 64 + kk; const bool ok = kk < 256 && lat >= 0 && lat < n_lat;
-            u32x4 kv = (u32x4){0u, 0u, 0u, 0u}, vv = (u32x4){0u, 0u, 0u, 0u};
-            if (ok) { const size_t go = (size_t)(seq_start + r + dil * lat) * 1536 + hd * 64 + c8 * 8; kv = *(const u32x4*)(Kb + go); vv = *(const u32x4*)(Vb + go); }
-            if (kk < 256) *(u32x4*)(Ks + kk * 72 + c8 * 8) = kv;
-#pragma unroll
-            for (int j = 0; j < 8; ++j) Vt[(c8 * 8 + j) * 280 + kk] = (bf16_t)((vv[j >> 1] >> ((j & 1) * 16)) & 0xffffu); }
-        if (tid < 129) bs[tid] = p.in[21][(int)BUCKET[g][tid] * 24 + hd];
-        __syncthreads();
-        const size_t qo = (size_t)(seq_start + r + dil * (q0 + 16 * w + fr)) * 1536 + hd * 64;
-        const bf16x8 aq0 = *(const bf16x8*)(Qb + qo + fq * 8), aq1 = *(const bf16x8*)(Qb + qo + 32 + fq * 8);
+    const int tid = ltid(), lane = tid & 63, w = tid >> 6, fr = lane & 15, fq = lane >> 4, G_ = gridDim.x;
+    for (int i = tid; i < 24 * 129; i += 512) { const int hd = i / 129, j = i % 129; BT[hd * 132 + j] = p.in[21][(int)BUCKET[hd >> 3][j] * 24 + hd]; }
+    u32x4 kreg[5], vreg[5]; bf16x8 q0r, q1r;
+    const int total = 24 * 192;
+    int it = lbid();
+#define ATT_LOAD(IT) do { const AttnGeom G = attn_geom(IT); \
+        _Pragma("unroll") for (int i = 0; i < 5; ++i) { const int e = tid + 512 * i, kk = e >> 3, c8 = e & 7, lat = G.q0 - 64 + kk; const bool ok = e < 2176 && kk < 256 && lat >= 0 && lat < G.n_lat; \
+            kreg[i] = (u32x4){0u, 0u, 0u, 0u}; vreg[i] = (u32x4){0u, 0u, 0u, 0u}; \
+            if (ok) { const size_t go = (size_t)(G.seq_start + G.r + G.dil * lat) * 1536 + G.hd * 64 + c8 * 8; kreg[i] = *(const u32x4*)(Kb + go); vreg[i] = *(const u32x4*)(Vb + go); } } \
+        const size_t qo = (size_t)(G.seq_start + G.r + G.dil * (G.q0 + 16 * w + fr)) * 1536 + G.hd * 64; \
+        q0r = *(const bf16x8*)(Qb + qo + fq * 8); q1r = *(const bf16x8*)(Qb + qo + 32 + fq * 8); } while (0)
+    if (it < total) ATT_LOAD(it);
+    for (; it < total; it += G_) {
+        const AttnGeom G = attn_geom(it);
+#pragma unroll
+        for (int i = 0; i < 5; ++i) { const int e = tid + 512 * i, kk = e >> 3, c8 = e & 7;
+            if (e < 2176) {
+                if (kk < 256) *(u32x4*)(Ks + kk * 72 + c8 * 8) = kreg[i];
+#pragma unroll
+                for (int j = 0; j < 8; ++j) Vt[(c8 * 8 + j) * 320 + (kk ^ (c8 << 3))] = (bf16_t)((vreg[i][j >> 1] >> ((j & 1) * 16)) & 0xffffu); } }
+        const bf16x8 aq0 = q0r, aq1 = q1r;
+        __syncthreads();
+        if (it + G_ < total) ATT_LOAD(it + G_);
+        const float* bs = BT + G.hd * 132;
         f32x4 s[9];
 #pragma unroll
         for (int kt = 0; kt < 9; ++kt) { const bf16_t* kr = Ks + (16 * w + 16 * kt + fr) * 72 + fq * 8;
@@ -600,8 +623,8 @@
 #pragma unroll
         for (int i = 0; i < 4; ++i) { const int qi = fq * 4 + i; float m = -3.0e38f;
 #pragma unroll
-            for (int kt = 0; kt < 9; ++kt) { const int rel = 16 * kt + fr - 64 - qi, klat = q0 - 64 + 16 * w + 16 * kt + fr;
-                const bool ok = rel >= -64 && rel <= 64 && klat >= 0 && klat < n_lat; const int bi = min(max(rel + 64, 0), 128);
+            for (int kt = 0; kt < 9; ++kt) { const int rel = 16 * kt + fr - 64 - qi, klat = G.q0 - 64 + 16 * w + 16 * kt + fr;
+                const bool ok = rel >= -64 && rel <= 64 && klat >= 0 && klat < G.n_lat; const int bi = min(max(rel + 64, 0), 128);
                 const float v = ok ? s[kt][i] + bs[bi] : -1.0e30f; s[kt][i] = v; m = fmaxf(m, v); }
             m = fmaxf(m, __shfl_xor(m, 1)); m = fmaxf(m, __shfl_xor(m, 2)); m = fmaxf(m, __shfl_xor(m, 4)); m = fmaxf(m, __shfl_xor(m, 8));
             float sum = 0.f;
@@ -622,14 +645,20 @@
 #pragma unroll
         for (int ks = 0; ks < 5; ++ks) { const bf16x8 ap = *(const bf16x8*)(Pw + fr * 168 + ks * 32 + fq * 8);
 #pragma unroll
-            for (int nt = 0; nt < 4; ++nt) o[nt] = __builtin_amdgcn_mfma_f32_16x16x32_bf16(ap, *(const bf16x8*)(Vt + (nt * 16 + fr) * 280 + 16 * w + ks * 32 + fq * 8), o[nt], 0, 0, 0); }
-#pragma unroll
-        for (int i = 0; i < 4; ++i) { const float inv = 1.0f / ls[i]; const int tok = seq_start + r + dil * (q0 + 16 * w + fq * 4 + i);
-#pragma unroll
-            for (int nt = 0; nt < 4; ++nt) Qb[(size_t)tok * 1536 + hd * 64 + nt * 16 + fr] = f2bf(o[nt][i] * inv);
-            if (fr == 0) LSE[(size_t)tok * 24 + hd] = mx[i] + __logf(ls[i]); }
-        __syncthreads();
-    }
+            for (int nt = 0; nt < 4; ++nt) { const int dim = nt * 16 + fr; o[nt] = __builtin_amdgcn_mfma_f32_16x16x32_bf16(ap, *(const bf16x8*)(Vt + dim * 320 + ((16 * w + ks * 32 + fq * 8) ^ ((dim >> 3) << 3))), o[nt], 0, 0, 0); } }
+        __syncthreads();
+#pragma unroll
+        for (int i = 0; i < 4; ++i) { const float inv = 1.0f / ls[i];
+#pragma unroll
+            for (int nt = 0; nt < 4; ++nt) Pw[(fq * 4 + i) * 168 + nt * 16 + fr] = f2bf(o[nt][i] * inv);
+            if (fr == 0) LSE[(size_t)(G.seq_start + G.r + G.dil * (G.q0 + 16 * w + fq * 4 + i)) * 24 + G.hd] = mx[i] + __logf(ls[i]); }
+        __syncthreads();
+#pragma unroll
+        for (int h = 0; h < 2; ++h) { const int c = lane + 64 * h, row = c >> 3, c8 = c & 7;
+            *(u32x4*)(Qb + (size_t)(G.seq_start + G.r + G.dil * (G.q0 + 16 * w + row)) * 1536 + G.hd * 64 + c8 * 8) = *(const u32x4*)(Pw + row * 168 + c8 * 8); }
+        __syncthreads();
+    }
+#undef ATT_LOAD
 }
 __device__ void attn_combine(const Params& p) {
     const bf16_t* Ab = (const bf16_t*)(p.ws + B_Q); const float* LSE = (const float*)(p.ws + SM_LSE); bf16_t* YA = (bf16_t*)(p.ws + B_YATT);
@@ -645,6 +674,68 @@
     }
 }
 
+
+#define XB_TMO      128
+#define XB_XCNT(j)  (256  + 64 * (j))
+#define XB_XSUB(j)  (1280 + 64 * (j))
+#define XB_XGEN(j)  (2304 + 64 * (j))
+#define XB_TOP      3328
+#define XB_TOPGEN   3392
+#define XCD_BAR_WORDS 3456
+#define XB_SPIN_CAP (1u << 18)
+__device__ __forceinline__ unsigned xb_ld(unsigned* p)              { return __hip_atomic_load(p, __ATOMIC_RELAXED, __HIP_MEMORY_SCOPE_AGENT); }
+__device__ __forceinline__ unsigned xb_add(unsigned* p, unsigned v) { return __hip_atomic_fetch_add(p, v, __ATOMIC_RELAXED, __HIP_MEMORY_SCOPE_AGENT); }
+__device__ __forceinline__ unsigned xb_xcc_id() { return (unsigned)__builtin_amdgcn_s_getreg((3 << 11) | 20) & 0xFu; }
+#define XB_SPIN(cond, bar) do { unsigned _sp = 0; while (cond) { __builtin_amdgcn_s_sleep(1); \
+    if ((++_sp & 255u) == 0u) { if (xb_ld(&(bar)[XB_TMO])) break; if (_sp > XB_SPIN_CAP) { atomicAdd(&(bar)[XB_TMO], 1u); break; } } } } while (0)
+struct XcdBarrier { unsigned* bar; unsigned x; volatile LAS unsigned* st; };
+__device__ __forceinline__ XcdBarrier xcd_barrier_post(unsigned* bar, volatile LAS unsigned* st) {
+    XcdBarrier b; b.bar = bar; b.x = xb_xcc_id(); b.st = st;
+    if (threadIdx.x == 0) (void)xb_add(&bar[XB_XCNT(b.x)], 1u);
+    return b;
+}
+__device__ __forceinline__ void xcd_barrier_complete(unsigned* bar, unsigned x, unsigned& nloc, unsigned& nx) {
+    const unsigned G = gridDim.x * gridDim.y * gridDim.z;
+    unsigned sum, cnt, mine, sp = 0u;
+    for (;;) {
+        sum = 0u; cnt = 0u; mine = 0u;
+#pragma unroll
+        for (unsigned j = 0; j < 16; ++j) { const unsigned c = xb_ld(&bar[XB_XCNT(j)]); sum += c; cnt += (c > 0u) ? 1u : 0u; mine = (j == x) ? c : mine; }
+        if (sum == G) break;
+        __builtin_amdgcn_s_sleep(1);
+        if ((++sp & 255u) == 0u) { if (xb_ld(&bar[XB_TMO])) break; if (sp > XB_SPIN_CAP) { atomicAdd(&bar[XB_TMO], 1u); break; } }
+    }
+    nloc = mine > 0u ? mine : 1u; nx = cnt > 0u ? cnt : 1u;
+}
+__device__ __forceinline__ void xcd_barrier(const XcdBarrier& b) {
+    asm volatile("s_waitcnt vmcnt(0)" ::: "memory");
+    __syncthreads();
+    if (threadIdx.x == 0) {
+        unsigned* bar = b.bar;
+        __builtin_amdgcn_s_waitcnt(0);
+        unsigned nloc = b.st[0], nx = b.st[1];
+        if (nloc == 0u) { xcd_barrier_complete(bar, b.x, nloc, nx); b.st[0] = nloc; b.st[1] = nx; }
+        const unsigned old = xb_add(&bar[XB_XSUB(b.x)], 1u);
+        const unsigned gen = old / nloc;
+        if (old + 1u == (gen + 1u) * nloc) {
+            __builtin_amdgcn_fence(__ATOMIC_RELEASE, "agent");
+            asm volatile("s_waitcnt vmcnt(0)" ::: "memory");
+            const unsigned og = xb_add(&bar[XB_TOP], 1u);
+            const unsigned tg = og / nx;
+            if (og + 1u == (tg + 1u) * nx) xb_add(&bar[XB_TOPGEN], 1u);
+            else XB_SPIN(xb_ld(&bar[XB_TOPGEN]) == tg, bar);
+            __builtin_amdgcn_fence(__ATOMIC_ACQUIRE, "agent");
+            xb_add(&bar[XB_XGEN(b.x)], 1u);
+            asm volatile("s_waitcnt vmcnt(0)" ::: "memory");
+        } else {
+            XB_SPIN(xb_ld(&bar[XB_XGEN(b.x)]) == gen, bar);
+            __builtin_amdgcn_fence(__ATOMIC_ACQUIRE, "agent");
+            asm volatile("s_waitcnt vmcnt(0)" ::: "memory");
+        }
+    }
+    __syncthreads();
+}
+
 __device__ __forceinline__ Gemm mk_gemm(const bf16_t* A, int lda, const bf16_t* Bt, int ldb, int K, int nM, int nN, int nb = 1, size_t sA = 0, size_t sB = 0) {
     Gemm g; g.A = A; g.Bt = Bt; g.lda = lda; g.ldb = ldb; g.K = K; g.nM = nM; g.nN = nN; g.nb = nb; g.sA = sA; g.sB = sB; return g; }
 
@@ -652,50 +743,54 @@
     extern __shared__ __attribute__((aligned(16))) unsigned char shm[];
     LAS unsigned char* lds = (LAS unsigned char*)shm;
     cg::grid_group grid = cg::this_grid();
+    volatile LAS unsigned* xst = (volatile LAS unsigned*)(lds + LDS_BYTES - 16);
+    XcdBarrier xb; xb.bar = (unsigned*)(p.ws + SM_BAR); xb.x = 0; xb.st = xst;
+    if (p.ph_hi - p.ph_lo > 1) { if (threadIdx.x == 0) { xst[0] = 0u; xst[1] = 0u; } __syncthreads(); xb = xcd_barrier_post((unsigned*)(p.ws + SM_BAR), xst); }
 #pragma nounroll
     for (int ph = p.ph_lo; ph < p.ph_hi; ++ph) {
         unsigned char* ws = p.ws; asm volatile("" : "+s"(ws));
         const int l = ph == 0 ? 0 : (ph - 1) / 14, kind = ph == 0 ? 0 : (ph - 1) % 14 + 1;
         bf16_t* W = (bf16_t*)(ws + WS_W); bf16_t* H = (bf16_t*)(ws + WS_H);
         bf16_t* HID = (bf16_t*)(ws + B_HID); bf16_t* Y = (bf16_t*)(ws + B_Y); bf16_t* A2 = (bf16_t*)(ws + B_A2);
-        bf16_t* Y1 = (bf16_t*)(ws + B_Y1); bf16_t* YS5 = (bf16_t*)(ws + B_YS5); bf16_t* Mb = (bf16_t*)(ws + B_M);
+        bf16_t* Y1 = (bf16_t*)(ws + B_Y1); bf16_t* Mb = (bf16_t*)(ws + B_M);
+        unsigned char* ob = (unsigned char*)p.out; asm volatile("" : "+s"(ob));
+        bf16_t* YS5 = (bf16_t*)(ob + O_YS5); const float* RSp = (const float*)(ws + SM_RS);
         const float* ng = p.in[2]; const float* gl_ = ng + l * 6 * DM;
 #ifdef PROBE_MASK
         for (int rep = 0, reps = ((PROBE_MASK >> kind) & 1) ? 2 : 1; rep < reps; ++rep)
 #endif
         switch (kind) {
         case 0:
-            cvt_ffn(p, shm, 0, 0); s5_stage1(p, 0);
-            norm_rows(p, true, nullptr, 0.f, nullptr, ng, H);
+            PREP(0) cvt_ffn(p, shm, 0, 0); s5_stage1(p, 0);
+            PREP(1) norm_rows(p, 0, 0.f, nullptr);
             break;
         case 1: case 12: {
-            if (kind == 1) s5_stage2(p, l);
-            __syncthreads();
-            EpiSwiglu e; e.O = HID; gemm_phase(lds, mk_gemm(H, DM, W + W_13, DM, DM, MT / 256, 44), e);
+            EpiSwiglu e; e.O = HID; e.rs = RSp; gemm_phase(lds, mk_gemm(H, DM, W + W_13, DM, DM, MT / 256, 44), e);
         } break;
         case 2: case 13: {
-            if (kind == 2) s5_stage3(p, l);
-            __syncthreads();
             EpiBf16 e; e.O = Y; e.ldc = DM; gemm_phase(lds, mk_gemm(HID, DFF, W + W_2, DFF, DFF, MT / 256, 8), e);
         } break;
         case 3:
-            cvt_mixer(p, shm, l);
-            norm_rows(p, false, Y, 0.5f, gl_ + 1 * DM, gl_ + 2 * DM, H);
+            PREP(0) cvt_mixer(p, shm, l);
+            s5_stage2(p, l);
+            norm_rows(p, 1, 0.5f, gl_ + 1 * DM);
+            if ((PROBE2 >> 1) & 1) norm_rows(p, 1, 0.0f, gl_ + 1 * DM);
             break;
         case 4: {
-            EpiWin e; e.ws = ws; gemm_phase(lds, mk_gemm(H, DM, W + W_IN, DM, DM, MT / 256, 54), e);
+            EpiWin e; e.ws = ws; e.rs = RSp; gemm_phase(lds, mk_gemm(H, DM, W + W_IN, DM, DM, MT / 256, 54), e);
         } break;
         case 5: {
-            { EpiS e; e.S = (float*)(ws + B_S); gemm_phase(lds, mk_gemm(A2, 512, (const bf16_t*)(ws + SM_G), 256, 256, NSUB / 256, 1, 64, (size_t)NSUB * 512, 65536), e); }
+            PREP(3) { EpiS e; e.S = (float*)(ob + O_S); gemm_phase(lds, mk_gemm(A2, 512, (const bf16_t*)(ws + SM_G), 256, 256, NSUB / 256, 1, 64, (size_t)NSUB * 512, 65536), e); }
             __syncthreads();
-            lru_items<0>(p, shm, l);
+            PREP(4) lru_items<0>(p, shm, l);
             attn_items(p, shm);
         } break;
         case 6:
-            lru_carry(p); s5_bscan(p, shm); attn_combine(p);
+            PREP(5) { lru_carry(p); s5_bscan(p, shm); attn_combine(p); }
+            s5_stage3(p, l);
             break;
         case 7: {
-            { EpiY e; e.Y1 = Y1; gemm_phase(lds, mk_gemm(A2, 512, (const bf16_t*)(ws + SM_Y), 512, 512, NSUB / 256, 1, 64, (size_t)NSUB * 512, 131072), e); }
+            PREP(3) { EpiY e; e.Y1 = Y1; gemm_phase(lds, mk_gemm(A2, 512, (const bf16_t*)(ws + SM_Y), 512, 512, NSUB / 256, 1, 64, (size_t)NSUB * 512, 131072), e); }
             __syncthreads();
             lru_items<1>(p, shm, l);
         } break;
@@ -711,15 +806,16 @@
             EpiBf16 e; e.O = Y; e.ldc = DM; gemm_phase(lds, mk_gemm(Mb, DM, W + W_OUT, DM, DM, MT / 256, 8), e);
         } break;
         case 11:
-            cvt_ffn(p, shm, l, 1);
-            norm_rows(p, false, Y, 1.0f, gl_ + 3 * DM, gl_ + 4 * DM, H);
+            PREP(0) cvt_ffn(p, shm, l, 1);
+            norm_rows(p, 1, 1.0f, gl_ + 3 * DM);
+            if ((PROBE2 >> 1) & 1) norm_rows(p, 1, 0.0f, gl_ + 3 * DM);
             break;
         default:
-            if (l == 0) { cvt_ffn(p, shm, 1, 0); s5_stage1(p, 1); }
-            norm_rows(p, false, Y, 0.5f, gl_ + 5 * DM, l == 0 ? ng + 6 * DM : nullptr, H);
+            if (l == 0) { PREP(0) cvt_ffn(p, shm, 1, 0); s5_stage1(p, 1); }
+            norm_rows(p, l == 0 ? 1 : 2, 0.5f, gl_ + 5 * DM);
             break;
         }
-        if (ph + 1 < p.ph_hi) grid.sync();
+        if (ph + 1 < p.ph_hi) { if (ph == p.ph_lo) grid.sync(); else xcd_barrier(xb); }
     }
 }
 constexpr int N_PHASES = 1 + 2 * 14;
@@ -742,6 +838,7 @@
     p.out = (float*)d_out; p.ws = (unsigned char*)d_ws;
 #if ONE_LAUNCH
     p.ph_lo = 0; p.ph_hi = N_PHASES;
+    if (hipMemsetAsync((char*)d_ws + SM_BAR, 0, XCD_BAR_WORDS * sizeof(unsigned), stream) != hipSuccess) { fprintf(stderr, "memset of the barrier words failed\n"); return; }
     void* args[] = {&p};
     hipError_t e = hipLaunchCooperativeKernel((void*)mega, dim3(grid), dim3(512), args, LDS_BYTES, stream);
     if (e != hipSuccess) fprintf(stderr, "cooperative launch failed: %s (grid %d)\n", hipGetErrorString(e), grid);
```

After: 12.42 ms. 1.02x faster.
